# Kernel optimization log

Measured on AMD Instinct MI355X. Metric: run time of the kernel, lower is better.

## Reference

```python
import jax, jax.numpy as jnp
from jax import lax

D_MODEL = 1024
BATCH = 4
SEQ = 8192
DEPTH = 4

N_A = DEPTH // 2
N_B = DEPTH - N_A
N_MEM = 256
HEAD_DIM = 64
RWKV_HEADS = 12
RWKV_DIM = RWKV_HEADS * HEAD_DIM
MEM_HEADS = 4
MEM_DIM = MEM_HEADS * HEAD_DIM
MIX_WIDTH = RWKV_DIM + MEM_DIM
DECAY_LORA = 64
AAA_LORA = 64
MV_LORA = 32
GATE_LORA = 128
RWKV_IN = 3 * RWKV_DIM + DECAY_LORA + AAA_LORA + GATE_LORA
A_IN = RWKV_IN + MEM_DIM
RWKV_SPLITS = (RWKV_DIM, 2 * RWKV_DIM, 3 * RWKV_DIM, 3 * RWKV_DIM + DECAY_LORA,
               3 * RWKV_DIM + DECAY_LORA + AAA_LORA)
MLA_HEADS = 12
QK_NOPE = 64
QK_ROPE = 32
V_HEAD = 64
Q_LORA = 512
KV_LORA = 256
B_IN = Q_LORA + MEM_DIM
FFN_HIDDEN = ((8 * D_MODEL + 3 * 256 - 1) // (3 * 256)) * 256
ROPE_BASE = 10000.0
NORM_EPS = 1e-6
LNX_EPS = 64e-5
Q_BLOCK = 128


def rms_norm(x, g, eps=NORM_EPS):
    xf = x.astype(jnp.float32)
    y = xf * lax.rsqrt(jnp.mean(xf * xf, axis=-1, keepdims=True) + eps)
    return (y * g.astype(jnp.float32)).astype(x.dtype)


def token_shift(t):
    return jnp.pad(t, ((0, 0), (1, 0), (0, 0)))[:, :-1]


def l2_normalize(t):
    tf = t.astype(jnp.float32)
    n = jnp.sqrt(jnp.sum(tf * tf, axis=-1, keepdims=True))
    return (tf / jnp.maximum(n, 1e-12)).astype(t.dtype)


def head_group_norm(y, g, b):
    yf = y.astype(jnp.float32)
    mu = jnp.mean(yf, axis=-1, keepdims=True)
    var = jnp.mean(jnp.square(yf - mu), axis=-1, keepdims=True)
    out = (yf - mu) * lax.rsqrt(var + LNX_EPS)
    out = out * g.reshape(RWKV_HEADS, HEAD_DIM).astype(jnp.float32) + b.reshape(RWKV_HEADS, HEAD_DIM).astype(jnp.float32)
    return out.astype(y.dtype)


def swiglu(h, w_gu, w_down):
    gate, up = jnp.split(h @ w_gu, 2, axis=-1)
    return (jax.nn.silu(gate) * up) @ w_down


def rope_tables(positions):
    half = QK_ROPE // 2
    inv_freq = ROPE_BASE ** (-jnp.arange(half, dtype=jnp.float32) / half)
    ang = positions.astype(jnp.float32)[..., None] * inv_freq
    return jnp.cos(ang), jnp.sin(ang)


def rope(t, cos, sin):
    tf = t.astype(jnp.float32)
    t1, t2 = jnp.split(tf, 2, axis=-1)
    return jnp.concatenate([t1 * cos - t2 * sin, t2 * cos + t1 * sin], axis=-1).astype(t.dtype)


def rwkv7_scan(r, decay, k, v, a, b):
    dtype = r.dtype
    bsz, _, nh, n = r.shape
    seqs = tuple(jnp.moveaxis(t.astype(jnp.float32), 1, 0) for t in (r, decay, k, v, a, b))

    def step(state, inp):
        r_t, w_t, k_t, v_t, a_t, b_t = inp
        sa = jnp.einsum('bhvk,bhk->bhv', state, a_t)
        state = (state * w_t[:, :, None, :] + sa[..., None] * b_t[:, :, None, :]
                 + v_t[..., None] * k_t[:, :, None, :])
        return state, jnp.einsum('bhvk,bhk->bhv', state, r_t)

    s0 = jnp.zeros((bsz, nh, n, n), jnp.float32)
    _, ys = lax.scan(step, s0, seqs)
    return jnp.moveaxis(ys, 0, 1).astype(dtype)


def memory_attention(q, mem_n, w_kv):
    bsz, n_mem, _ = mem_n.shape
    mkv = mem_n @ w_kv
    mk = mkv[..., :MEM_DIM].reshape(bsz, n_mem, MEM_HEADS, HEAD_DIM)
    mv = mkv[..., MEM_DIM:].reshape(bsz, n_mem, MEM_HEADS, HEAD_DIM)
    s = jnp.einsum('bshd,bmhd->bhsm', q, mk, preferred_element_type=jnp.float32) * (HEAD_DIM ** -0.5)
    p = jax.nn.softmax(s, axis=-1).astype(mv.dtype)
    o = jnp.einsum('bhsm,bmhd->bshd', p, mv)
    return o.reshape(q.shape[0], q.shape[1], MEM_DIM)


def causal_mla_attention(q_nope, q_rope, k_nope, k_rope, v):
    bsz, s_len, nh, _ = q_nope.shape
    nb = s_len // Q_BLOCK
    key_pos = jnp.arange(s_len)
    scale = (QK_NOPE + QK_ROPE) ** -0.5

    def to_blocks(t):
        return jnp.moveaxis(t.reshape((bsz, nb, Q_BLOCK) + t.shape[2:]), 1, 0)

    def block(args):
        qn, qr, blk = args
        s = (jnp.einsum('bqhd,bkhd->bhqk', qn, k_nope, preferred_element_type=jnp.float32)
             + jnp.einsum('bqhd,bkd->bhqk', qr, k_rope, preferred_element_type=jnp.float32)) * scale
        q_pos = blk * Q_BLOCK + jnp.arange(Q_BLOCK)
        s = jnp.where(key_pos[None, :] <= q_pos[:, None], s, -jnp.inf)
        p = jax.nn.softmax(s, axis=-1).astype(v.dtype)
        return jnp.einsum('bhqk,bkhd->bqhd', p, v)

    out = lax.map(block, (to_blocks(q_nope), to_blocks(q_rope), jnp.arange(nb)))
    return jnp.moveaxis(out, 0, 1).reshape(bsz, s_len, nh * v.shape[-1])


def setup_inputs(seed: int = 0) -> dict:
    key = jax.random.key(seed)
    keys = iter(jax.random.split(key, 64))

    def nrm(shape, scale):
        return jax.random.normal(next(keys), shape, jnp.float32) * scale

    def gain(shape):
        return 1.0 + nrm(shape, 0.02)

    def unif(shape, lo, hi):
        return jax.random.uniform(next(keys), shape, jnp.float32, lo, hi)

    nv = max(N_A - 1, 0)
    qk_up = MLA_HEADS * (QK_NOPE + QK_ROPE)
    kv_up = MLA_HEADS * (QK_NOPE + V_HEAD)
    return {
        'x': nrm((BATCH, SEQ, D_MODEL), 1.0),
        'mem': nrm((BATCH, N_MEM, D_MODEL), 1.0),
        'positions': (jnp.arange(SEQ, dtype=jnp.int32)[None, :]
                      + jax.random.randint(next(keys), (BATCH, 1), 0, 1024, jnp.int32)),
        'mem_norm_g': gain((D_MODEL,)),
        'a_norm1_g': gain((N_A, D_MODEL)),
        'a_w_in': nrm((N_A, D_MODEL, A_IN), D_MODEL ** -0.5),
        'a_shift_mu': unif((N_A, RWKV_IN), 0.0, 1.0),
        'a_decay_up': nrm((N_A, DECAY_LORA, RWKV_DIM), 0.5 * DECAY_LORA ** -0.5),
        'a_decay_bias': unif((N_A, RWKV_DIM), -6.0, 0.5),
        'a_aaa_up': nrm((N_A, AAA_LORA, RWKV_DIM), AAA_LORA ** -0.5),
        'a_aaa_bias': nrm((N_A, RWKV_DIM), 0.1),
        'a_gate_up': nrm((N_A, GATE_LORA, RWKV_DIM), GATE_LORA ** -0.5),
        'a_k_k': 0.85 + nrm((N_A, RWKV_DIM), 0.05),
        'a_k_a': 1.0 + nrm((N_A, RWKV_DIM), 0.05),
        'a_r_k': nrm((N_A, RWKV_HEADS, HEAD_DIM), 0.1),
        'a_lnx_g': gain((N_A, RWKV_DIM)),
        'a_lnx_b': nrm((N_A, RWKV_DIM), 0.02),
        'a_mem_kv': nrm((N_A, D_MODEL, 2 * MEM_DIM), D_MODEL ** -0.5),
        'a_w_out': nrm((N_A, MIX_WIDTH, D_MODEL), MIX_WIDTH ** -0.5),
        'a_norm2_g': gain((N_A, D_MODEL)),
        'a_ffn_gu': nrm((N_A, D_MODEL, 2 * FFN_HIDDEN), D_MODEL ** -0.5),
        'a_ffn_down': nrm((N_A, FFN_HIDDEN, D_MODEL), FFN_HIDDEN ** -0.5),
        'vres_mu': unif((nv, D_MODEL), 0.0, 1.0),
        'vres_down': nrm((nv, D_MODEL, MV_LORA), D_MODEL ** -0.5),
        'vres_up': nrm((nv, MV_LORA, RWKV_DIM), MV_LORA ** -0.5),
        'vres_bias': nrm((nv, RWKV_DIM), 0.1),
        'kv_norm_g': gain((D_MODEL,)),
        'kv_w_down': nrm((D_MODEL, KV_LORA + QK_ROPE), D_MODEL ** -0.5),
        'kv_latent_g': gain((KV_LORA,)),
        'kv_w_up': nrm((KV_LORA, kv_up), KV_LORA ** -0.5),
        'b_norm1_g': gain((N_B, D_MODEL)),
        'b_w_in': nrm((N_B, D_MODEL, B_IN), D_MODEL ** -0.5),
        'b_q_norm_g': gain((N_B, Q_LORA)),
        'b_q_up': nrm((N_B, Q_LORA, qk_up), Q_LORA ** -0.5),
        'b_mem_kv': nrm((N_B, D_MODEL, 2 * MEM_DIM), D_MODEL ** -0.5),
        'b_w_out': nrm((N_B, MIX_WIDTH, D_MODEL), MIX_WIDTH ** -0.5),
        'b_norm2_g': gain((N_B, D_MODEL)),
        'b_ffn_gu': nrm((N_B, D_MODEL, 2 * FFN_HIDDEN), D_MODEL ** -0.5),
        'b_ffn_down': nrm((N_B, FFN_HIDDEN, D_MODEL), FFN_HIDDEN ** -0.5),
        'final_norm_g': gain((D_MODEL,)),
    }


def reference(x, mem, positions, mem_norm_g,
              a_norm1_g, a_w_in, a_shift_mu, a_decay_up, a_decay_bias, a_aaa_up, a_aaa_bias,
              a_gate_up, a_k_k, a_k_a, a_r_k, a_lnx_g, a_lnx_b, a_mem_kv, a_w_out, a_norm2_g,
              a_ffn_gu, a_ffn_down,
              vres_mu, vres_down, vres_up, vres_bias,
              kv_norm_g, kv_w_down, kv_latent_g, kv_w_up,
              b_norm1_g, b_w_in, b_q_norm_g, b_q_up, b_mem_kv, b_w_out, b_norm2_g,
              b_ffn_gu, b_ffn_down,
              final_norm_g):
    bsz, s_len, _ = x.shape

    def heads(t, nh):
        return t.reshape(bsz, s_len, nh, HEAD_DIM)

    mem_n = rms_norm(mem, mem_norm_g)
    cos, sin = rope_tables(positions)
    v_first = None
    k_nope = k_rope = v_mla = None

    for layer in range(DEPTH):
        if layer < N_A:
            i = layer
            h = rms_norm(x, a_norm1_g[i])
            proj = h @ a_w_in[i]
            p_tm, q_mem = proj[..., :RWKV_IN], proj[..., RWKV_IN:]
            p_tm = p_tm + (token_shift(p_tm) - p_tm) * a_shift_mu[i]
            r, k, v, d_lo, a_lo, g_lo = jnp.split(p_tm, RWKV_SPLITS, axis=-1)
            log_w = -jax.nn.softplus(-(a_decay_bias[i] + jnp.tanh(d_lo) @ a_decay_up[i])) - 0.5
            decay = jnp.exp(-jnp.exp(log_w.astype(jnp.float32)))
            lr = jax.nn.sigmoid(a_aaa_bias[i] + a_lo @ a_aaa_up[i])
            gate = jax.nn.sigmoid(g_lo) @ a_gate_up[i]
            if i == 0:
                v_first = v
            else:
                hv = h + (token_shift(h) - h) * vres_mu[i - 1]
                v = v + (v_first - v) * jax.nn.sigmoid(
                    vres_bias[i - 1] + (hv @ vres_down[i - 1]) @ vres_up[i - 1])
            kk = l2_normalize(heads(k * a_k_k[i], RWKV_HEADS))
            k = k * (1.0 + (lr - 1.0) * a_k_a[i])
            rh, kh, vh, lrh = (heads(t, RWKV_HEADS) for t in (r, k, v, lr))
            y = rwkv7_scan(rh, heads(decay, RWKV_HEADS), kh, vh, -kk, kk * lrh)
            y = head_group_norm(y, a_lnx_g[i], a_lnx_b[i])
            y = y + jnp.sum(rh * kh * a_r_k[i], axis=-1, keepdims=True) * vh
            y_mix = y.reshape(bsz, s_len, RWKV_DIM) * gate
            m = memory_attention(heads(q_mem, MEM_HEADS), mem_n, a_mem_kv[i])
            x = x + jnp.concatenate([y_mix, m], axis=-1) @ a_w_out[i]
            x = x + swiglu(rms_norm(x, a_norm2_g[i]), a_ffn_gu[i], a_ffn_down[i])
        else:
            j = layer - N_A
            if j == 0:
                hk = rms_norm(x, kv_norm_g)
                ckr = hk @ kv_w_down
                c_kv = rms_norm(ckr[..., :KV_LORA], kv_latent_g)
                k_rope = rope(ckr[..., KV_LORA:], cos, sin)
                kv = (c_kv @ kv_w_up).reshape(bsz, s_len, MLA_HEADS, QK_NOPE + V_HEAD)
                k_nope, v_mla = kv[..., :QK_NOPE], kv[..., QK_NOPE:]
            h = rms_norm(x, b_norm1_g[j])
            proj = h @ b_w_in[j]
            c_q = rms_norm(proj[..., :Q_LORA], b_q_norm_g[j])
            q_mem = proj[..., Q_LORA:]
            q = (c_q @ b_q_up[j]).reshape(bsz, s_len, MLA_HEADS, QK_NOPE + QK_ROPE)
            q_nope = q[..., :QK_NOPE]
            q_rope = rope(q[..., QK_NOPE:], cos[:, :, None, :], sin[:, :, None, :])
            o = causal_mla_attention(q_nope, q_rope, k_nope, k_rope, v_mla)
            m = memory_attention(heads(q_mem, MEM_HEADS), mem_n, b_mem_kv[j])
            x = x + jnp.concatenate([o, m], axis=-1) @ b_w_out[j]
            x = x + swiglu(rms_norm(x, b_norm2_g[j]), b_ffn_gu[j], b_ffn_down[j])

    return rms_norm(x, final_norm_g)
```

## Files before the change

kernel.hip:

```cpp
#include <hip/hip_runtime.h>
#include <hip/hip_cooperative_groups.h>
#include <cstdio>
#include <cstdint>
namespace cg = cooperative_groups;
#define PROBE_DUP 0

typedef unsigned short bf16_t;
typedef short bf16x8 __attribute__((ext_vector_type(8)));
typedef float f32x16 __attribute__((ext_vector_type(16)));
typedef _Float16 h8 __attribute__((ext_vector_type(8)));
typedef unsigned u32x4 __attribute__((ext_vector_type(4)));
typedef float f32x2 __attribute__((ext_vector_type(2)));
#define LAS __attribute__((address_space(3)))
typedef float f32x4 __attribute__((ext_vector_type(4)));

constexpr int T = 32768, S = 8192;
constexpr int LDP = 2944;
constexpr int LDS_BYTES = 73728 + 16;

constexpr size_t WS_WA = 0;
constexpr size_t WS_WF = WS_WA + 10485760;
constexpr size_t WS_H = WS_WF + 17825792;
constexpr size_t WS_P = WS_H + 67108864;
constexpr size_t WS_Z = WS_P + 192937984;
constexpr size_t ZSZ = 50331648;
constexpr size_t WS_LIN = WS_Z + 4 * ZSZ;
constexpr size_t WS_RK = WS_LIN + 20971520;
constexpr size_t WS_ROPE = WS_RK + 1572864;
constexpr size_t WS_KMEM = WS_ROPE + 4194304;
constexpr size_t WS_VTMEM = WS_KMEM + 524288;
constexpr size_t WS_MEMN = WS_VTMEM + 524288;
constexpr size_t WS_HALO = WS_MEMN + 2097152;
constexpr size_t WS_BAR = WS_HALO + 1507328;
constexpr size_t WS_END = WS_BAR + 16384;
constexpr size_t WS_KFULL = WS_Z;
constexpr size_t WS_VT = WS_KFULL + 75497472;
constexpr size_t WS_PROJB = WS_VT + 50331648;
constexpr size_t WS_QFULL = WS_P;
constexpr size_t WS_CQ = WS_QFULL + 75497472;
constexpr size_t WS_CKR = WS_CQ + 33554432;
constexpr size_t WS_CKV = WS_CKR + 50331648;
constexpr size_t A_WIN = 0, A_DEC = 3014656, A_AAA = 3063808, A_GATE = 3112960, A_VUP = 3211264, A_MKV = 3260416, A_WOUT = 3784704;
constexpr size_t B_WIN = 0, B_QUP = 786432, B_MKV = 1376256, B_WOUT = 1900544, B_KVD = 2949120, B_KVU = 3342336;
constexpr size_t F_GU = 0, F_DOWN = 5767168;

struct Params { const float* in[40]; float* out; char* ws; int ph_lo, ph_hi; };

__device__ __forceinline__ bf16_t f2bf(float f) { unsigned u = __float_as_uint(f); u += 0x7fffu + ((u >> 16) & 1u); return (bf16_t)(u >> 16); }
__device__ __forceinline__ unsigned pk2(float lo, float hi) { return (unsigned)f2bf(lo) | ((unsigned)f2bf(hi) << 16); }
__device__ __forceinline__ float bflo(unsigned u) { return __uint_as_float(u << 16); }
__device__ __forceinline__ float bfhi(unsigned u) { return __uint_as_float(u & 0xffff0000u); }
__device__ __forceinline__ float bf2f(bf16_t v) { return __uint_as_float((unsigned)v << 16); }
__device__ __forceinline__ float wave_sum(float v) {
#pragma unroll
    for (int o = 32; o; o >>= 1) v += __shfl_xor(v, o);
    return v;
}
template <int CTRL> __device__ __forceinline__ float dppmov(float x) { return __int_as_float(__builtin_amdgcn_update_dpp(0, __float_as_int(x), CTRL, 0xF, 0xF, true)); }
__device__ __forceinline__ float reduce16(float x) {
    x += dppmov<0xB1>(x); x += dppmov<0x4E>(x); x += dppmov<0x141>(x); x += dppmov<0x140>(x); return x;
}
__device__ __forceinline__ int opaque_tid() { int t = threadIdx.x; asm volatile("" : "+v"(t)); return t; }
__device__ __forceinline__ float sigmoidf_(float x) { return 1.f / (1.f + __expf(-x)); }

__device__ void rmsnorm_phase(const float* x, int nrows, const float* g1, bf16_t* o1, const float* g2, bf16_t* o2, float* of) {
    const int tid_ = opaque_tid(), lane = tid_ & 63, gw = blockIdx.x * 4 + (tid_ >> 6), nw = gridDim.x * 4;
    for (int row = gw; row < nrows; row += nw) {
        const float4* xr = (const float4*)(x + (size_t)row * 1024);
        float4 v[4]; float ss = 0.f;
#pragma unroll
        for (int i = 0; i < 4; ++i) { v[i] = xr[lane + 64 * i]; ss += v[i].x * v[i].x + v[i].y * v[i].y + v[i].z * v[i].z + v[i].w * v[i].w; }
        ss = wave_sum(ss);
        const float rs = rsqrtf(ss * (1.f / 1024.f) + 1e-6f);
#pragma unroll
        for (int i = 0; i < 4; ++i) {
            const float4 g = ((const float4*)g1)[lane + 64 * i];
            const float a = v[i].x * rs, b = v[i].y * rs, c = v[i].z * rs, d = v[i].w * rs;
            if (of) { float4 o; o.x = a * g.x; o.y = b * g.y; o.z = c * g.z; o.w = d * g.w; ((float4*)(of + (size_t)row * 1024))[lane + 64 * i] = o; }
            else {
                uint2 w; w.x = pk2(a * g.x, b * g.y); w.y = pk2(c * g.z, d * g.w);
                *(uint2*)(o1 + (size_t)row * 1024 + (lane + 64 * i) * 4) = w;
                if (o2) { const float4 h = ((const float4*)g2)[lane + 64 * i]; uint2 w2; w2.x = pk2(a * h.x, b * h.y); w2.y = pk2(c * h.z, d * h.w);
                    *(uint2*)(o2 + (size_t)row * 1024 + (lane + 64 * i) * 4) = w2; }
            }
        }
    }
}

struct ConvJob { const float* src; int ld; int ncols; int kvalid; bf16_t* dst; int dstK; int ngran; int swiglu; const float* rscale; int rsmode; };
__device__ void run_conv(const ConvJob& j, int& rot, char* smem, int vb, int G) {
#ifdef NO_CONV
    return;
#endif

    bf16_t* lds = (bf16_t*)smem;
    const int tid = opaque_tid(), nkt = j.dstK >> 6, units = j.ngran * nkt;
    for (int u = (vb + G - rot) % G; u < units; u += G) {
        const int g = u / nkt, kt = u - g * nkt, k0 = kt * 64;
        int col0 = j.swiglu ? ((g & 1) * 2816 + 32 * (g >> 1)) : 32 * g;
        const bool colok = (col0 + 32 <= j.ncols);
#pragma unroll
        for (int i = 0; i < 8; ++i) {
            const int kr = (tid >> 5) + 8 * i, c = tid & 31, k = k0 + kr;
            float v = 0.f;
            if (colok && k < j.kvalid) {
                v = j.src[(size_t)k * j.ld + col0 + c];
                if (j.rsmode == 1) v *= (1.f - j.rscale[k]); else if (j.rsmode == 2) v *= j.rscale[k];
            }
            lds[c * 72 + kr] = f2bf(v);
        }
        __syncthreads();
        { const int c = tid >> 3, kc = (tid & 7) * 8;
          const uint4 w = *(const uint4*)(lds + c * 72 + kc);
          *(uint4*)(j.dst + (size_t)(g * 32 + c) * j.dstK + k0 + kc) = w; }
        __syncthreads();
    }
    rot = (rot + units) % G;
}
__device__ bool get_conv_job(const Params& p, int kind, int L, int idx, ConvJob& c) {
    bf16_t* WA = (bf16_t*)(p.ws + WS_WA); bf16_t* WF = (bf16_t*)(p.ws + WS_WF);
    c.swiglu = 0; c.rscale = nullptr; c.rsmode = 0;
    if (kind == 1) {
        if (idx == 0) { c.src = (L < 2) ? p.in[20] + (size_t)L * 1024 * 5632 : p.in[37] + (size_t)(L - 2) * 1024 * 5632; c.ld = 5632; c.ncols = 5632; c.kvalid = 1024; c.dst = WF + F_GU; c.dstK = 1024; c.ngran = 176; c.swiglu = 1; return true; }
        if (idx == 1) { c.src = (L < 2) ? p.in[21] + (size_t)L * 2816 * 1024 : p.in[38] + (size_t)(L - 2) * 2816 * 1024; c.ld = 1024; c.ncols = 1024; c.kvalid = 2816; c.dst = WF + F_DOWN; c.dstK = 2816; c.ngran = 32; return true; }
        return false;
    }
    if (L < 2) {
        const int i = L;
        switch (idx) {
        case 0: c.src = p.in[5] + (size_t)i * 1024 * 2816; c.ld = 2816; c.ncols = 2816; c.kvalid = 1024; c.dst = WA + A_WIN; c.dstK = 1024; c.ngran = 88; return true;
        case 1: c.src = p.in[7] + (size_t)i * 64 * 768; c.ld = 768; c.ncols = 768; c.kvalid = 64; c.dst = WA + A_DEC; c.dstK = 64; c.ngran = 24; return true;
        case 2: c.src = p.in[9] + (size_t)i * 64 * 768; c.ld = 768; c.ncols = 768; c.kvalid = 64; c.dst = WA + A_AAA; c.dstK = 64; c.ngran = 24; return true;
        case 3: c.src = p.in[11] + (size_t)i * 128 * 768; c.ld = 768; c.ncols = 768; c.kvalid = 128; c.dst = WA + A_GATE; c.dstK = 128; c.ngran = 24; return true;
        case 4: c.src = p.in[17] + (size_t)i * 1024 * 512; c.ld = 512; c.ncols = 512; c.kvalid = 1024; c.dst = WA + A_MKV; c.dstK = 1024; c.ngran = 16; return true;
        case 5: c.src = p.in[18] + (size_t)i * 1024 * 1024; c.ld = 1024; c.ncols = 1024; c.kvalid = 1024; c.dst = WA + A_WOUT; c.dstK = 1024; c.ngran = 32; return true;
        }
        if (i == 0) return false;
        switch (idx) {
        case 6: c.src = p.in[23]; c.ld = 32; c.ncols = 32; c.kvalid = 1024; c.dst = WA + A_WIN + (size_t)2816 * 1024; c.dstK = 1024; c.ngran = 1; c.rscale = p.in[22]; c.rsmode = 1; return true;
        case 7: c.src = p.in[23]; c.ld = 32; c.ncols = 32; c.kvalid = 1024; c.dst = WA + A_WIN + (size_t)2848 * 1024; c.dstK = 1024; c.ngran = 1; c.rscale = p.in[22]; c.rsmode = 2; return true;
        case 8: c.src = p.in[23]; c.ld = 32; c.ncols = 0; c.kvalid = 1024; c.dst = WA + A_WIN + (size_t)2880 * 1024; c.dstK = 1024; c.ngran = 2; return true;
        case 9: c.src = p.in[24]; c.ld = 768; c.ncols = 768; c.kvalid = 32; c.dst = WA + A_VUP; c.dstK = 64; c.ngran = 24; return true;
        }
        return false;
    }
    const int j = L - 2;
    switch (idx) {
    case 0: c.src = p.in[31] + (size_t)j * 1024 * 768; c.ld = 768; c.ncols = 768; c.kvalid = 1024; c.dst = WA + B_WIN; c.dstK = 1024; c.ngran = 24; return true;
    case 1: c.src = p.in[33] + (size_t)j * 512 * 1152; c.ld = 1152; c.ncols = 1152; c.kvalid = 512; c.dst = WA + B_QUP; c.dstK = 512; c.ngran = 36; return true;
    case 2: c.src = p.in[34] + (size_t)j * 1024 * 512; c.ld = 512; c.ncols = 512; c.kvalid = 1024; c.dst = WA + B_MKV; c.dstK = 1024; c.ngran = 16; return true;
    case 3: c.src = p.in[35] + (size_t)j * 1024 * 1024; c.ld = 1024; c.ncols = 1024; c.kvalid = 1024; c.dst = WA + B_WOUT; c.dstK = 1024; c.ngran = 32; return true;
    }
    if (j != 0) return false;
    if (idx == 4) { c.src = p.in[27]; c.ld = 288; c.ncols = 288; c.kvalid = 1024; c.dst = WA + B_KVD; c.dstK = 1024; c.ngran = 12; return true; }
    if (idx == 5) { c.src = p.in[29]; c.ld = 1536; c.ncols = 1536; c.kvalid = 256; c.dst = WA + B_KVU; c.dstK = 256; c.ngran = 48; return true; }
    return false;
}

enum { E_BF16 = 0, E_F32, E_RESID, E_SWIGLU, E_DECAY, E_SIGB, E_KV, E_MEMKV, E_MULG };
struct Epi { void* o0; void* o1; const float* bias; const float* resid; int ldc; bf16_t* halo; };
struct GemmJob { const bf16_t* A; int lda; const bf16_t* W; int K, M, N, kind; Epi e; };

template <int E, int MI> __device__ __forceinline__ void epilogue(const f32x16 (&acc)[MI][2], int m0, int n0, int wm, int wn, int lane, const Epi& e) {
    const int half = lane >> 5, l31 = lane & 31;
    if (E == E_SWIGLU) {
        bf16_t* o = (bf16_t*)e.o0; const int col = (n0 >> 1) + wn * 32 + l31;
#pragma unroll
        for (int mi = 0; mi < MI; ++mi)
#pragma unroll
            for (int i = 0; i < 16; ++i) {
                const int row = m0 + wm * (MI * 32) + mi * 32 + 8 * (i >> 2) + 4 * half + (i & 3);
                const float g = acc[mi][0][i], u = acc[mi][1][i];
                o[(size_t)row * 2816 + col] = f2bf(g * sigmoidf_(g) * u);
            }
        return;
    }
#pragma unroll
    for (int mi = 0; mi < MI; ++mi)
#pragma unroll
        for (int ni = 0; ni < 2; ++ni) {
            const int col = n0 + wn * 64 + ni * 32 + l31;
            const int rbase = m0 + wm * (MI * 32) + mi * 32 + 4 * half;
            if (E == E_KV || E == E_MEMKV) {
                const bool isv = (E == E_KV) ? ((col & 127) >= 64) : (col >= 256);
                if (isv) {
#pragma unroll
                    for (int g = 0; g < 4; ++g) {
                        const int row = rbase + 8 * g;
                        uint2 w; w.x = pk2(acc[mi][ni][4 * g], acc[mi][ni][4 * g + 1]); w.y = pk2(acc[mi][ni][4 * g + 2], acc[mi][ni][4 * g + 3]);
                        size_t idx;
                        if (E == E_KV) { const int b = row >> 13, s = row & 8191, head = col >> 7, d = (col & 127) - 64; idx = ((size_t)(b * 12 + head) * 64 + d) * 8192 + s; }
                        else { const int b = row >> 8, mi_ = row & 255, head = (col - 256) >> 6, d = col & 63; idx = ((size_t)(b * 4 + head) * 64 + d) * 256 + mi_; }
                        *(uint2*)((bf16_t*)e.o1 + idx) = w;
                    }
                } else {
#pragma unroll
                    for (int i = 0; i < 16; ++i) {
                        const int row = rbase + 8 * (i >> 2) + (i & 3);
                        size_t idx;
                        if (E == E_KV) { const int b = row >> 13, s = row & 8191, head = col >> 7, c = col & 127; idx = ((size_t)(b * 12 + head) * 8192 + s) * 96 + c; }
                        else { const int b = row >> 8, mi_ = row & 255, head = col >> 6, d = col & 63; idx = ((size_t)(b * 4 + head) * 256 + mi_) * 64 + d; }
                        ((bf16_t*)e.o0)[idx] = f2bf(acc[mi][ni][i]);
                    }
                }
                continue;
            }
            float bias = 0.f;
            if (E == E_DECAY || E == E_SIGB) bias = e.bias[col];
#pragma unroll
            for (int i = 0; i < 16; ++i) {
                const int row = rbase + 8 * (i >> 2) + (i & 3);
                const float v = acc[mi][ni][i];
                const size_t idx = (size_t)row * e.ldc + col;
                if (E == E_BF16) {
                    const bf16_t b = f2bf(v);
                    ((bf16_t*)e.o0)[idx] = b;
                    if (e.halo && (row & 127) == 127) e.halo[(size_t)(row >> 7) * e.ldc + col] = b;
                } else if (E == E_F32) ((float*)e.o0)[idx] = v;
                else if (E == E_RESID) ((float*)e.o0)[idx] = e.resid[idx] + v;
                else if (E == E_DECAY) ((_Float16*)e.o0)[idx] = (_Float16)(0.60653066f * sigmoidf_(bias + v));
                else if (E == E_SIGB) ((bf16_t*)e.o0)[idx] = f2bf(sigmoidf_(bias + v));
                else if (E == E_MULG) { bf16_t* o = (bf16_t*)e.o0; o[idx] = f2bf(bf2f(o[idx]) * v); }
            }
        }
}

#define EPI_DISPATCH(MI_) switch (gj.kind) { \
        case E_BF16: epilogue<E_BF16, MI_>(acc, m0, n0, wm, wn, lane, e); break; \
        case E_F32: epilogue<E_F32, MI_>(acc, m0, n0, wm, wn, lane, e); break; \
        case E_RESID: epilogue<E_RESID, MI_>(acc, m0, n0, wm, wn, lane, e); break; \
        case E_SWIGLU: epilogue<E_SWIGLU, MI_>(acc, m0, n0, wm, wn, lane, e); break; \
        case E_DECAY: epilogue<E_DECAY, MI_>(acc, m0, n0, wm, wn, lane, e); break; \
        case E_SIGB: epilogue<E_SIGB, MI_>(acc, m0, n0, wm, wn, lane, e); break; \
        case E_KV: epilogue<E_KV, MI_>(acc, m0, n0, wm, wn, lane, e); break; \
        case E_MEMKV: epilogue<E_MEMKV, MI_>(acc, m0, n0, wm, wn, lane, e); break; \
        default: epilogue<E_MULG, MI_>(acc, m0, n0, wm, wn, lane, e); break; }

__device__ void gemm_job(const GemmJob& gj, int& rot, char* smem) {
    const bf16_t* A = gj.A; const bf16_t* W = gj.W; const int lda = gj.lda, K = gj.K, M = gj.M, N = gj.N; const Epi& e = gj.e;
#ifdef NO_GEMM
    return;
#endif

    const int tid = opaque_tid(), lane = tid & 63, wave = tid >> 6, wm = wave >> 1, wn = wave & 1;
    const int ntn = N >> 7, ntiles = (M >> 7) * ntn, KT = K >> 6, G = gridDim.x;
    bf16_t* sA = (bf16_t*)smem;
    bf16_t* sB = sA + 2 * 128 * 72;
    const int half = lane >> 5, l31 = lane & 31;
    const int bp = (blockIdx.x + G - rot) % G, xcd = bp & 7, li = bp >> 3, GL = G >> 3;
    const int mpx = (M >> 7) >> 3, mgsz = mpx < 8 ? mpx : 8, tpx = mpx * ntn, gsz = mgsz * ntn;
    for (int idx = li; idx < tpx; idx += GL) {
        const int grp = idx / gsz, rem = idx - grp * gsz, tn = rem / mgsz, tm = xcd * mpx + grp * mgsz + (rem - tn * mgsz), m0 = tm << 7, n0 = tn << 7;
        f32x16 acc[2][2];
#pragma unroll
        for (int a = 0; a < 2; ++a)
#pragma unroll
            for (int b = 0; b < 2; ++b)
#pragma unroll
                for (int i = 0; i < 16; ++i) acc[a][b][i] = 0.f;
        u32x4 ra[4], rb[4];
        const bf16_t* Ag = A + (size_t)(m0 + (tid >> 3)) * lda + (tid & 7) * 8;
        const bf16_t* Wg = W + (size_t)(n0 + (tid >> 3)) * K + (tid & 7) * 8;
#pragma unroll
        for (int i = 0; i < 4; ++i) { ra[i] = *(const u32x4*)(Ag + (size_t)(32 * i) * lda); rb[i] = *(const u32x4*)(Wg + (size_t)(32 * i) * K); }
        const int lofs = (tid >> 3) * 72 + (tid & 7) * 8;
#pragma unroll
        for (int i = 0; i < 4; ++i) { *(u32x4*)(sA + lofs + 32 * i * 72) = ra[i]; *(u32x4*)(sB + lofs + 32 * i * 72) = rb[i]; }
        if (KT > 1) {
#pragma unroll
            for (int i = 0; i < 4; ++i) { ra[i] = *(const u32x4*)(Ag + (size_t)(32 * i) * lda + 64); rb[i] = *(const u32x4*)(Wg + (size_t)(32 * i) * K + 64); }
        }
        __syncthreads();
        for (int kt = 0; kt < KT; ++kt) {
            const int buf = kt & 1;
            if (kt + 1 < KT) {
                bf16_t* da = sA + (buf ^ 1) * 128 * 72 + lofs; bf16_t* db = sB + (buf ^ 1) * 128 * 72 + lofs;
#pragma unroll
                for (int i = 0; i < 4; ++i) { *(u32x4*)(da + 32 * i * 72) = ra[i]; *(u32x4*)(db + 32 * i * 72) = rb[i]; }
            }
            if (kt + 2 < KT) {
#pragma unroll
                for (int i = 0; i < 4; ++i) { ra[i] = *(const u32x4*)(Ag + (size_t)(32 * i) * lda + (kt + 2) * 64); rb[i] = *(const u32x4*)(Wg + (size_t)(32 * i) * K + (kt + 2) * 64); }
            }
            const bf16_t* a_ = sA + buf * 128 * 72 + (wm * 64 + l31) * 72 + half * 8;
            const bf16_t* b_ = sB + buf * 128 * 72 + (wn * 64 + l31) * 72 + half * 8;
#define LDF(P_, O_) (*(const bf16x8*)((P_) + (O_)))
#define MFMA4(A0, A1, B0, B1) acc[0][0] = __builtin_amdgcn_mfma_f32_32x32x16_bf16(A0, B0, acc[0][0], 0, 0, 0); acc[0][1] = __builtin_amdgcn_mfma_f32_32x32x16_bf16(A0, B1, acc[0][1], 0, 0, 0); \
            acc[1][0] = __builtin_amdgcn_mfma_f32_32x32x16_bf16(A1, B0, acc[1][0], 0, 0, 0); acc[1][1] = __builtin_amdgcn_mfma_f32_32x32x16_bf16(A1, B1, acc[1][1], 0, 0, 0);
            __builtin_amdgcn_sched_barrier(0);
            bf16x8 fa0 = LDF(a_, 0), fb0 = LDF(b_, 0), fb1 = LDF(b_, 32 * 72), fa1 = LDF(a_, 32 * 72);
            bf16x8 ga0 = LDF(a_, 16), gb0 = LDF(b_, 16), gb1 = LDF(b_, 32 * 72 + 16), ga1 = LDF(a_, 32 * 72 + 16);
            __builtin_amdgcn_sched_barrier(0);
            MFMA4(fa0, fa1, fb0, fb1)
            fa0 = LDF(a_, 32); fb0 = LDF(b_, 32); fb1 = LDF(b_, 32 * 72 + 32); fa1 = LDF(a_, 32 * 72 + 32);
            __builtin_amdgcn_sched_barrier(0);
            MFMA4(ga0, ga1, gb0, gb1)
            ga0 = LDF(a_, 48); gb0 = LDF(b_, 48); gb1 = LDF(b_, 32 * 72 + 48); ga1 = LDF(a_, 32 * 72 + 48);
            __builtin_amdgcn_sched_barrier(0);
            MFMA4(fa0, fa1, fb0, fb1)
            MFMA4(ga0, ga1, gb0, gb1)
#undef LDF
#undef MFMA4
            __syncthreads();
        }
        EPI_DISPATCH(2)
    }
    rot = (rot + 8 * (tpx % GL)) % G;
}

__device__ void gemm_job256(const GemmJob& gj, int& rot, char* smem) {
#ifdef NO_GEMM
    return;
#endif
    const bf16_t* A = gj.A; const bf16_t* W = gj.W; const int lda = gj.lda, K = gj.K, M = gj.M, N = gj.N; const Epi& e = gj.e;
    const int tid = opaque_tid(), lane = tid & 63, wave = tid >> 6, wm = wave >> 1, wn = wave & 1;
    const int ntn = N >> 7, ntiles = (M >> 8) * ntn, KT = K >> 5, G = gridDim.x;
    bf16_t* sA = (bf16_t*)smem;
    bf16_t* sB = sA + 2 * 256 * 40;
    const int half = lane >> 5, l31 = lane & 31;
    for (int t = (blockIdx.x + G - rot) % G; t < ntiles; t += G) {
        const int tm = t / ntn, tn = t - tm * ntn, m0 = tm << 8, n0 = tn << 7;
        f32x16 acc[4][2];
#pragma unroll
        for (int a = 0; a < 4; ++a)
#pragma unroll
            for (int b = 0; b < 2; ++b)
#pragma unroll
                for (int i = 0; i < 16; ++i) acc[a][b][i] = 0.f;
        u32x4 ra[4], rb[2];
        const bf16_t* Ag = A + (size_t)(m0 + (tid >> 2)) * lda + (tid & 3) * 8;
        const bf16_t* Wg = W + (size_t)(n0 + (tid >> 2)) * K + (tid & 3) * 8;
#pragma unroll
        for (int i = 0; i < 4; ++i) ra[i] = *(const u32x4*)(Ag + (size_t)(64 * i) * lda);
#pragma unroll
        for (int i = 0; i < 2; ++i) rb[i] = *(const u32x4*)(Wg + (size_t)(64 * i) * K);
        const int lofs = (tid >> 2) * 40 + (tid & 3) * 8;
#pragma unroll
        for (int i = 0; i < 4; ++i) *(u32x4*)(sA + lofs + 64 * i * 40) = ra[i];
#pragma unroll
        for (int i = 0; i < 2; ++i) *(u32x4*)(sB + lofs + 64 * i * 40) = rb[i];
        __syncthreads();
        for (int kt = 0; kt < KT; ++kt) {
            const int buf = kt & 1;
            if (kt + 1 < KT) {
#pragma unroll
                for (int i = 0; i < 4; ++i) ra[i] = *(const u32x4*)(Ag + (size_t)(64 * i) * lda + (kt + 1) * 32);
#pragma unroll
                for (int i = 0; i < 2; ++i) rb[i] = *(const u32x4*)(Wg + (size_t)(64 * i) * K + (kt + 1) * 32);
            }
            const bf16_t* a_ = sA + buf * 256 * 40 + (wm * 128 + l31) * 40 + half * 8;
            const bf16_t* b_ = sB + buf * 128 * 40 + (wn * 64 + l31) * 40 + half * 8;
#pragma unroll
            for (int kk = 0; kk < 2; ++kk) {
                bf16x8 af[4], bfr[2];
#pragma unroll
                for (int mi = 0; mi < 4; ++mi) af[mi] = *(const bf16x8*)(a_ + mi * 32 * 40 + kk * 16);
#pragma unroll
                for (int ni = 0; ni < 2; ++ni) bfr[ni] = *(const bf16x8*)(b_ + ni * 32 * 40 + kk * 16);
#pragma unroll
                for (int mi = 0; mi < 4; ++mi)
#pragma unroll
                    for (int ni = 0; ni < 2; ++ni) acc[mi][ni] = __builtin_amdgcn_mfma_f32_32x32x16_bf16(af[mi], bfr[ni], acc[mi][ni], 0, 0, 0);
            }
            if (kt + 1 < KT) {
                bf16_t* da = sA + (buf ^ 1) * 256 * 40 + lofs; bf16_t* db = sB + (buf ^ 1) * 128 * 40 + lofs;
#pragma unroll
                for (int i = 0; i < 4; ++i) *(u32x4*)(da + 64 * i * 40) = ra[i];
#pragma unroll
                for (int i = 0; i < 2; ++i) *(u32x4*)(db + 64 * i * 40) = rb[i];
            }
            __syncthreads();
        }
        switch (gj.kind) {
        case E_BF16: epilogue<E_BF16, 4>(acc, m0, n0, wm, wn, lane, e); break;
        case E_RESID: epilogue<E_RESID, 4>(acc, m0, n0, wm, wn, lane, e); break;
        case E_SWIGLU: epilogue<E_SWIGLU, 4>(acc, m0, n0, wm, wn, lane, e); break;
        default: epilogue<E_KV, 4>(acc, m0, n0, wm, wn, lane, e); break;
        }
    }
    rot = (rot + ntiles) % G;
}

template <int DQK, bool CAUSAL>
__device__ void attn_phase(const bf16_t* Q, int ldq, int qcol0, const bf16_t* Kb, size_t k_bh_stride, const bf16_t* VT, size_t vt_bh_stride, int vt_ld,
                           int nheads, int nkeys, const float* rope, float scl, bf16_t* O, int ldo, int ocol0, int& rot, char* smem, int vb, int G) {
#ifdef NO_ATTN
    return;
#endif

    constexpr int KS = DQK + 8, NKK = DQK / 16, KCH = DQK / 8, NKL = (64 * KCH) / 256;
    const int tid = opaque_tid(), lane = tid & 63, wave = tid >> 6, half = lane >> 5, l31 = lane & 31;
    bf16_t* sK = (bf16_t*)smem;
    bf16_t* sV = sK + 2 * 64 * KS;
    const int nbh = 4 * nheads, upx = (nbh >> 3) * 64;
    const int bp = (vb + G - rot) % G, xcd = bp & 7, li = bp >> 3, GL = G >> 3;
    for (int idx = li; idx < upx; idx += GL) {
        const int hr = idx >> 6, qi = idx & 63, qb = (hr & 1) ? 63 - qi : qi, bh = xcd + 8 * hr, b = bh / nheads, h = bh - b * nheads;
        const int q0 = qb * 128 + wave * 32, q = q0 + l31;
        const size_t tokq = (size_t)b * S + q;
        bf16x8 qf[NKK];
        { const bf16_t* qp = Q + tokq * ldq + qcol0 + h * DQK + half * 8;
#pragma unroll
          for (int kk = 0; kk < NKK; ++kk) qf[kk] = *(const bf16x8*)(qp + kk * 16); }
        if (rope) {
            const float* rp = rope + tokq * 32 + half * 8;
            const float4 c0 = *(const float4*)rp, c1 = *(const float4*)(rp + 4), s0 = *(const float4*)(rp + 16), s1 = *(const float4*)(rp + 20);
            u32x4 qa = __builtin_bit_cast(u32x4, qf[NKK - 2]), qb_ = __builtin_bit_cast(u32x4, qf[NKK - 1]);
#define ROT2(D, CA, SA, CB, SB) { const float x1l = bflo(qa[D]), x1h = bfhi(qa[D]), x2l = bflo(qb_[D]), x2h = bfhi(qb_[D]); \
              qa[D] = pk2(x1l * CA - x2l * SA, x1h * CB - x2h * SB); qb_[D] = pk2(x2l * CA + x1l * SA, x2h * CB + x1h * SB); }
            ROT2(0, c0.x, s0.x, c0.y, s0.y) ROT2(1, c0.z, s0.z, c0.w, s0.w) ROT2(2, c1.x, s1.x, c1.y, s1.y) ROT2(3, c1.z, s1.z, c1.w, s1.w)
#undef ROT2
            qf[NKK - 2] = __builtin_bit_cast(bf16x8, qa); qf[NKK - 1] = __builtin_bit_cast(bf16x8, qb_);
        }
        const int ntiles = CAUSAL ? (qb * 2 + 2) : (nkeys >> 6);
        f32x16 o[2];
#pragma unroll
        for (int a = 0; a < 2; ++a)
#pragma unroll
            for (int i = 0; i < 16; ++i) o[a][i] = 0.f;
        float m = -1e30f, l = 0.f;
        const bf16_t* Kg = Kb + (size_t)bh * k_bh_stride;
        const bf16_t* Vg = VT + (size_t)bh * vt_bh_stride + (size_t)(tid >> 3) * vt_ld + (tid & 7) * 8;
        u32x4 rk[NKL], rv[2];
#pragma unroll
        for (int i = 0; i < NKL; ++i) rk[i] = *(const u32x4*)(Kg + (size_t)(tid + 256 * i) * 8);
#pragma unroll
        for (int i = 0; i < 2; ++i) rv[i] = *(const u32x4*)(Vg + (size_t)(32 * i) * vt_ld);
#pragma unroll
        for (int i = 0; i < NKL; ++i) { const int c = tid + 256 * i; *(u32x4*)(sK + (c / KCH) * KS + (c % KCH) * 8) = rk[i]; }
#pragma unroll
        for (int i = 0; i < 2; ++i) *(u32x4*)(sV + ((tid >> 3) + 32 * i) * 72 + (tid & 7) * 8) = rv[i];
        __syncthreads();
        for (int kt = 0; kt < ntiles; ++kt) {
            const int buf = kt & 1;
            if (kt + 1 < ntiles) {
#pragma unroll
                for (int i = 0; i < NKL; ++i) rk[i] = *(const u32x4*)(Kg + (size_t)(kt + 1) * 64 * DQK + (size_t)(tid + 256 * i) * 8);
#pragma unroll
                for (int i = 0; i < 2; ++i) rv[i] = *(const u32x4*)(Vg + (size_t)(32 * i) * vt_ld + (kt + 1) * 64);
            }
            if (!CAUSAL || kt * 64 <= q0 + 31) {
                const bf16_t* kb_ = sK + buf * 64 * KS + l31 * KS + half * 8;
                const bf16_t* vb_ = sV + buf * 64 * 72 + l31 * 72 + 4 * half;
                f32x16 s[2];
                bf16x8 kf0[NKK], kf1[NKK];
                __builtin_amdgcn_sched_barrier(0);
#pragma unroll
                for (int kk = 0; kk < NKK; ++kk) kf0[kk] = *(const bf16x8*)(kb_ + kk * 16);
#pragma unroll
                for (int kk = 0; kk < NKK; ++kk) kf1[kk] = *(const bf16x8*)(kb_ + 32 * KS + kk * 16);
                __builtin_amdgcn_sched_barrier(0);
#pragma unroll
                for (int i = 0; i < 16; ++i) { s[0][i] = 0.f; s[1][i] = 0.f; }
#pragma unroll
                for (int kk = 0; kk < NKK; ++kk) s[0] = __builtin_amdgcn_mfma_f32_32x32x16_bf16(kf0[kk], qf[kk], s[0], 0, 0, 0);
#pragma unroll
                for (int kk = 0; kk < NKK; ++kk) s[1] = __builtin_amdgcn_mfma_f32_32x32x16_bf16(kf1[kk], qf[kk], s[1], 0, 0, 0);
                uint2 vfr[2][2][2][2];
#pragma unroll
                for (int kb = 0; kb < 2; ++kb)
#pragma unroll
                    for (int g = 0; g < 2; ++g)
#pragma unroll
                        for (int db = 0; db < 2; ++db) {
                            const bf16_t* vp = vb_ + db * 32 * 72 + kb * 32 + 16 * g;
                            vfr[kb][g][db][0] = *(const uint2*)vp; vfr[kb][g][db][1] = *(const uint2*)(vp + 8);
                        }
                __builtin_amdgcn_sched_barrier(0);
                if (CAUSAL && kt * 64 + 63 > q0) {
#pragma unroll
                    for (int kb = 0; kb < 2; ++kb)
#pragma unroll
                        for (int i = 0; i < 16; ++i) { const int key = kt * 64 + kb * 32 + 8 * (i >> 2) + 4 * half + (i & 3); if (key > q) s[kb][i] = -1e30f; }
                }
                float mx = s[0][0];
#pragma unroll
                for (int kb = 0; kb < 2; ++kb)
#pragma unroll
                    for (int i = 0; i < 16; ++i) mx = fmaxf(mx, s[kb][i]);
                mx = fmaxf(mx, __shfl_xor(mx, 32));
                const float mn = fmaxf(m, mx), alpha = exp2f((m - mn) * scl), mc = mn * scl;
                m = mn;
                float ls = 0.f;
#pragma unroll
                for (int kb = 0; kb < 2; ++kb)
#pragma unroll
                    for (int i = 0; i < 16; ++i) { const float pv = exp2f(s[kb][i] * scl - mc); s[kb][i] = pv; ls += pv; }
                l = l * alpha + ls;
#pragma unroll
                for (int a = 0; a < 2; ++a)
#pragma unroll
                    for (int i = 0; i < 16; ++i) o[a][i] *= alpha;
#pragma unroll
                for (int kb = 0; kb < 2; ++kb)
#pragma unroll
                    for (int g = 0; g < 2; ++g) {
                        u32x4 pu;
#pragma unroll
                        for (int j = 0; j < 4; ++j) pu[j] = pk2(s[kb][8 * g + 2 * j], s[kb][8 * g + 2 * j + 1]);
                        const bf16x8 pf = __builtin_bit_cast(bf16x8, pu);
#pragma unroll
                        for (int db = 0; db < 2; ++db) {
                            u32x4 vu; vu[0] = vfr[kb][g][db][0].x; vu[1] = vfr[kb][g][db][0].y; vu[2] = vfr[kb][g][db][1].x; vu[3] = vfr[kb][g][db][1].y;
                            o[db] = __builtin_amdgcn_mfma_f32_32x32x16_bf16(__builtin_bit_cast(bf16x8, vu), pf, o[db], 0, 0, 0);
                        }
                    }
            }
            if (kt + 1 < ntiles) {
                bf16_t* dk = sK + (buf ^ 1) * 64 * KS; bf16_t* dv = sV + (buf ^ 1) * 64 * 72;
#pragma unroll
                for (int i = 0; i < NKL; ++i) { const int c = tid + 256 * i; *(u32x4*)(dk + (c / KCH) * KS + (c % KCH) * 8) = rk[i]; }
#pragma unroll
                for (int i = 0; i < 2; ++i) *(u32x4*)(dv + ((tid >> 3) + 32 * i) * 72 + (tid & 7) * 8) = rv[i];
            }
            __syncthreads();
        }
        l += __shfl_xor(l, 32);
        const float inv = 1.f / l;
        bf16_t* op = O + tokq * ldo + ocol0 + h * 64 + 4 * half;
#pragma unroll
        for (int db = 0; db < 2; ++db)
#pragma unroll
            for (int g = 0; g < 4; ++g) {
                uint2 w; w.x = pk2(o[db][4 * g] * inv, o[db][4 * g + 1] * inv); w.y = pk2(o[db][4 * g + 2] * inv, o[db][4 * g + 3] * inv);
                *(uint2*)(op + db * 32 + 8 * g) = w;
            }
    }
    rot = (rot + 8 * (upx % GL)) % G;
}

__device__ void lora_in_phase(const Params& p, int layer) {
#ifdef NO_LIN
    return;
#endif

    const bf16_t* P = (const bf16_t*)(p.ws + WS_P); bf16_t* LIN = (bf16_t*)(p.ws + WS_LIN);
    const float* mu = p.in[6] + (size_t)layer * 2560 + 2304;
    const int tid_ = opaque_tid(), lane = tid_ & 63, gw = blockIdx.x * 4 + (tid_ >> 6), nw = gridDim.x * 4;
    const float4 m4 = *(const float4*)(mu + lane * 4);
    for (int tok = gw; tok < T; tok += nw) {
        const int s = tok & (S - 1);
        const uint2 c = *(const uint2*)(P + (size_t)tok * LDP + 2304 + lane * 4);
        uint2 pv; pv.x = 0; pv.y = 0;
        if (s) pv = *(const uint2*)(P + (size_t)(tok - 1) * LDP + 2304 + lane * 4);
        float v0 = bflo(c.x), v1 = bfhi(c.x), v2 = bflo(c.y), v3 = bfhi(c.y);
        v0 += (bflo(pv.x) - v0) * m4.x; v1 += (bfhi(pv.x) - v1) * m4.y; v2 += (bflo(pv.y) - v2) * m4.z; v3 += (bfhi(pv.y) - v3) * m4.w;
        if (lane < 16) { v0 = tanhf(v0); v1 = tanhf(v1); v2 = tanhf(v2); v3 = tanhf(v3); }
        else if (lane >= 32) { v0 = sigmoidf_(v0); v1 = sigmoidf_(v1); v2 = sigmoidf_(v2); v3 = sigmoidf_(v3); }
        uint2 w; w.x = pk2(v0, v1); w.y = pk2(v2, v3);
        *(uint2*)(LIN + (size_t)tok * 320 + lane * 4) = w;
        if (layer == 1) {
            float vd = 0.f;
            if (lane < 32) { vd = bf2f(P[(size_t)tok * LDP + 2816 + lane]); if (s) vd += bf2f(P[(size_t)(tok - 1) * LDP + 2848 + lane]); }
            LIN[(size_t)tok * 320 + 256 + lane] = f2bf(vd);
        }
    }
}

__device__ void prep_phase(const Params& p, int layer) {
#ifdef NO_PREP
    return;
#endif

    bf16_t* P = (bf16_t*)(p.ws + WS_P);
    bf16_t* Z2 = (bf16_t*)(p.ws + WS_Z + ZSZ);
    bf16_t* Z3 = (bf16_t*)(p.ws + WS_Z + 2 * ZSZ);
    bf16_t* Z4 = (bf16_t*)(p.ws + WS_Z + 3 * ZSZ);
    const bf16_t* HALO = (const bf16_t*)(p.ws + WS_HALO);
    float* RK = (float*)(p.ws + WS_RK);
    const float* mu = p.in[6] + (size_t)layer * 2560;
    const float* kkw = p.in[12] + (size_t)layer * 768; const float* kaw = p.in[13] + (size_t)layer * 768; const float* rkw = p.in[14] + (size_t)layer * 768;
    const int tid = opaque_tid(), tokl = tid >> 4, cg4 = (tid & 15) * 4;
    for (int u = blockIdx.x; u < 256 * 12; u += gridDim.x) {
        const int mt = u / 12, h = u - mt * 12, m0 = mt * 128, hc = h * 64 + cg4;
        const float4 mur = *(const float4*)(mu + hc), muk = *(const float4*)(mu + 768 + hc), muv = *(const float4*)(mu + 1536 + hc);
        const float4 kkw4 = *(const float4*)(kkw + hc), kaw4 = *(const float4*)(kaw + hc), rkw4 = *(const float4*)(rkw + hc);
        for (int it = 7; it >= 0; --it) {
            const int tok = m0 + it * 16 + tokl, s = tok & (S - 1);
            bf16_t* pr = P + (size_t)tok * LDP + hc;
            const uint2 cr = *(const uint2*)pr, ck = *(const uint2*)(pr + 768), cv = *(const uint2*)(pr + 1536);
            uint2 qr, qk, qv; qr.x = qr.y = qk.x = qk.y = qv.x = qv.y = 0;
            if (s) {
                const bf16_t* pp = (it == 0 && tokl == 0) ? (HALO + (size_t)(mt - 1) * LDP + hc) : (P + (size_t)(tok - 1) * LDP + hc);
                qr = *(const uint2*)pp; qk = *(const uint2*)(pp + 768); qv = *(const uint2*)(pp + 1536);
            }
            const size_t zi = (size_t)tok * 768 + hc;
            const uint2 lr2 = *(const uint2*)(Z2 + zi);
            uint2 vs2, vf2; vs2.x = vs2.y = vf2.x = vf2.y = 0;
            if (layer == 1) { vs2 = *(const uint2*)(Z3 + zi); vf2 = *(const uint2*)(Z4 + zi); }
            __syncthreads();
            float r[4] = {bflo(cr.x), bfhi(cr.x), bflo(cr.y), bfhi(cr.y)}, k[4] = {bflo(ck.x), bfhi(ck.x), bflo(ck.y), bfhi(ck.y)}, v[4] = {bflo(cv.x), bfhi(cv.x), bflo(cv.y), bfhi(cv.y)};
            const float rp[4] = {bflo(qr.x), bfhi(qr.x), bflo(qr.y), bfhi(qr.y)}, kp[4] = {bflo(qk.x), bfhi(qk.x), bflo(qk.y), bfhi(qk.y)}, vp[4] = {bflo(qv.x), bfhi(qv.x), bflo(qv.y), bfhi(qv.y)};
            const float mr[4] = {mur.x, mur.y, mur.z, mur.w}, mk[4] = {muk.x, muk.y, muk.z, muk.w}, mv[4] = {muv.x, muv.y, muv.z, muv.w};
            const float lr[4] = {bflo(lr2.x), bfhi(lr2.x), bflo(lr2.y), bfhi(lr2.y)};
            const float vs[4] = {bflo(vs2.x), bfhi(vs2.x), bflo(vs2.y), bfhi(vs2.y)}, vf[4] = {bflo(vf2.x), bfhi(vf2.x), bflo(vf2.y), bfhi(vf2.y)};
            const float kkw_[4] = {kkw4.x, kkw4.y, kkw4.z, kkw4.w}, kaw_[4] = {kaw4.x, kaw4.y, kaw4.z, kaw4.w}, rkw_[4] = {rkw4.x, rkw4.y, rkw4.z, rkw4.w};
            float kk[4], n2 = 0.f, rks = 0.f, bb[4];
#pragma unroll
            for (int j = 0; j < 4; ++j) {
                r[j] += (rp[j] - r[j]) * mr[j]; k[j] += (kp[j] - k[j]) * mk[j]; v[j] += (vp[j] - v[j]) * mv[j];
                if (layer == 1) v[j] += (vf[j] - v[j]) * vs[j];
                kk[j] = k[j] * kkw_[j]; n2 += kk[j] * kk[j];
                k[j] = k[j] * (1.f + (lr[j] - 1.f) * kaw_[j]);
                rks += r[j] * k[j] * rkw_[j];
            }
            n2 = reduce16(n2); rks = reduce16(rks);
            const float inv = 1.f / fmaxf(sqrtf(n2), 1e-12f);
#pragma unroll
            for (int j = 0; j < 4; ++j) { kk[j] *= inv; bb[j] = kk[j] * lr[j]; }
            uint2 w;
            w.x = pk2(r[0], r[1]); w.y = pk2(r[2], r[3]); *(uint2*)pr = w;
            w.x = pk2(k[0], k[1]); w.y = pk2(k[2], k[3]); *(uint2*)(pr + 768) = w;
            w.x = pk2(v[0], v[1]); w.y = pk2(v[2], v[3]); *(uint2*)(pr + 1536) = w;
            if (layer == 0) *(uint2*)(Z4 + zi) = w;
            w.x = pk2(bb[0], bb[1]); w.y = pk2(bb[2], bb[3]); *(uint2*)(Z2 + zi) = w;
            w.x = pk2(kk[0], kk[1]); w.y = pk2(kk[2], kk[3]); *(uint2*)(Z3 + zi) = w;
            if ((tid & 15) == 0) RK[(size_t)tok * 12 + h] = rks;
        }
        __syncthreads();
    }
}

__device__ void scan_phase(const Params& p, char* smem) {
#ifdef NO_SCAN
    return;
#endif

    const bf16_t* P = (const bf16_t*)(p.ws + WS_P);
    const _Float16* E = (const _Float16*)(p.ws + WS_Z);
    const bf16_t* Bv = (const bf16_t*)(p.ws + WS_Z + ZSZ);
    const bf16_t* KK = (const bf16_t*)(p.ws + WS_Z + 2 * ZSZ);
    bf16_t* Y = (bf16_t*)(p.ws + WS_H);
    float* sW = (float*)smem; float* sK = sW + 2048; float* sA = sK + 2048; float* sB = sA + 2048; float* sR = sB + 2048; float* sV = sR + 2048; float* sY = sV + 512; float* sYp = sY + 512;
    const int tid = opaque_tid(), lane = tid & 63, wave = tid >> 6, row = wave * 4 + (lane >> 4), kg = lane & 15;
    const int st_l = tid >> 3, c8 = (tid & 7) * 8;
    for (int u = blockIdx.x; u < 192; u += gridDim.x) {
        const int b = u / 48, h = (u % 48) >> 2, qt = u & 3;
        const size_t tok0 = (size_t)b * S;
        f32x2 S01 = {0.f, 0.f}, S23 = {0.f, 0.f};
        struct SR { u32x4 r, k, a, b, v; h8 e; };
        SR RA, RB; RA.v = (u32x4){0u, 0u, 0u, 0u}; RB.v = RA.v;
        auto gload = [&](SR& R_, int ch) {
            u32x4& gr = R_.r; u32x4& gk = R_.k; u32x4& ga = R_.a; u32x4& gb = R_.b; u32x4& gv = R_.v; h8& ge = R_.e;
            const size_t tok = tok0 + ch * 32 + st_l;
            gr = *(const u32x4*)(P + tok * LDP + h * 64 + c8);
            gk = *(const u32x4*)(P + tok * LDP + 768 + h * 64 + c8);
            ga = *(const u32x4*)(KK + tok * 768 + h * 64 + c8);
            gb = *(const u32x4*)(Bv + tok * 768 + h * 64 + c8);
            ge = *(const h8*)(E + tok * 768 + h * 64 + c8);
            if (tid < 64) { const size_t tk = tok0 + ch * 32 + (tid >> 1); gv = *(const u32x4*)(P + tk * LDP + 1536 + h * 64 + qt * 16 + (tid & 1) * 8); }
        };
        auto st4 = [&](float* dst, const u32x4& g) {
            f32x4 a, c; a[0] = bflo(g[0]); a[1] = bfhi(g[0]); a[2] = bflo(g[1]); a[3] = bfhi(g[1]); c[0] = bflo(g[2]); c[1] = bfhi(g[2]); c[2] = bflo(g[3]); c[3] = bfhi(g[3]);
            *(f32x4*)dst = a; *(f32x4*)(dst + 4) = c;
        };
        gload(RA, 0); gload(RB, 1);
        auto body = [&](SR& R_, int ch) {
            u32x4& gr = R_.r; u32x4& gk = R_.k; u32x4& ga = R_.a; u32x4& gb = R_.b; u32x4& gv = R_.v; h8& ge = R_.e;
            {
                const int o = st_l * 64 + c8;
                st4(sR + o, gr); st4(sK + o, gk); st4(sA + o, ga); st4(sB + o, gb);
                float4 a, c; a.x = __expf(-(float)ge[0]); a.y = __expf(-(float)ge[1]); a.z = __expf(-(float)ge[2]); a.w = __expf(-(float)ge[3]);
                c.x = __expf(-(float)ge[4]); c.y = __expf(-(float)ge[5]); c.z = __expf(-(float)ge[6]); c.w = __expf(-(float)ge[7]);
                *(float4*)(sW + o) = a; *(float4*)(sW + o + 4) = c;
                if (tid < 64) st4(sV + (tid >> 1) * 16 + (tid & 1) * 8, gv);
            }
            __syncthreads();
            if (ch + 2 < 256) gload(R_, ch + 2);
            {
                unsigned a_cur = (unsigned)(size_t)(LAS char*)(sW + kg * 4), v_cur = (unsigned)(size_t)(LAS char*)(sV + row);
                f32x4 w0, k0, a0, b0, r0, w1, k1, a1, b1, r1, w2, k2, a2, b2, r2, w3, k3, a3, b3, r3; float v0, v1, v2, v3;
#define SCAN_LOAD(W, K, A, B, R, V, AD, VD) asm volatile("ds_read_b128 %0, %6\n\tds_read_b128 %1, %6 offset:8192\n\tds_read_b128 %2, %6 offset:16384\n\tds_read_b128 %3, %6 offset:24576\n\tds_read_b128 %4, %6 offset:32768\n\tds_read_b32 %5, %7" \
                    : "=&v"(W), "=&v"(K), "=&v"(A), "=&v"(B), "=&v"(R), "=&v"(V) : "v"(AD), "v"(VD) : "memory")
#define SCAN_WAIT(W, K, A, B, R, V, DEP) asm volatile("s_waitcnt lgkmcnt(6)" : "+v"(W), "+v"(K), "+v"(A), "+v"(B), "+v"(R), "+v"(V), "+v"(DEP) :: "memory")
#define SCAN_WAIT0(W, K, A, B, R, V, DEP) asm volatile("s_waitcnt lgkmcnt(0)" : "+v"(W), "+v"(K), "+v"(A), "+v"(B), "+v"(R), "+v"(V), "+v"(DEP) :: "memory")
#define SCAN_STEP(W, K, A, B, R, V, YV) { \
                    f32x2 t = S01 * (f32x2){A[0], A[1]}; t = __builtin_elementwise_fma(S23, (f32x2){A[2], A[3]}, t); \
                    const float d = reduce16(t[0] + t[1]); const f32x2 sa2 = {-d, -d}, v2_ = {V, V}; \
                    const f32x2 u01 = __builtin_elementwise_fma(sa2, (f32x2){B[0], B[1]}, v2_ * (f32x2){K[0], K[1]}); \
                    const f32x2 u23 = __builtin_elementwise_fma(sa2, (f32x2){B[2], B[3]}, v2_ * (f32x2){K[2], K[3]}); \
                    S01 = __builtin_elementwise_fma(S01, (f32x2){W[0], W[1]}, u01); S23 = __builtin_elementwise_fma(S23, (f32x2){W[2], W[3]}, u23); \
                    f32x2 y2 = S01 * (f32x2){R[0], R[1]}; y2 = __builtin_elementwise_fma(S23, (f32x2){R[2], R[3]}, y2); \
                    YV = y2[0] + y2[1]; }
                SCAN_LOAD(w0, k0, a0, b0, r0, v0, a_cur, v_cur);
                { const unsigned an = a_cur + 256, vn = v_cur + 64; SCAN_LOAD(w1, k1, a1, b1, r1, v1, an, vn); }
                float yv = 0.f;
                float* ypw = sYp + row * 16 + kg;
#pragma unroll 1
                for (int q = 0; q < 8; ++q) {
                    const int sb = (q & 3) * 4;
                    SCAN_WAIT(w0, k0, a0, b0, r0, v0, yv);
                    { const unsigned an = a_cur + 512, vn = v_cur + 128; SCAN_LOAD(w2, k2, a2, b2, r2, v2, an, vn); }
                    SCAN_STEP(w0, k0, a0, b0, r0, v0, yv)
                    ypw[sb * 256] = yv;
                    SCAN_WAIT(w1, k1, a1, b1, r1, v1, yv);
                    { const unsigned an = a_cur + 768, vn = v_cur + 192; SCAN_LOAD(w3, k3, a3, b3, r3, v3, an, vn); }
                    SCAN_STEP(w1, k1, a1, b1, r1, v1, yv)
                    ypw[(sb + 1) * 256] = yv;
                    SCAN_WAIT(w2, k2, a2, b2, r2, v2, yv);
                    a_cur += 1024; v_cur += 256;
                    SCAN_LOAD(w0, k0, a0, b0, r0, v0, a_cur, v_cur);
                    SCAN_STEP(w2, k2, a2, b2, r2, v2, yv)
                    ypw[(sb + 2) * 256] = yv;
                    SCAN_WAIT(w3, k3, a3, b3, r3, v3, yv);
                    { const unsigned an = a_cur + 256, vn = v_cur + 64; SCAN_LOAD(w1, k1, a1, b1, r1, v1, an, vn); }
                    SCAN_STEP(w3, k3, a3, b3, r3, v3, yv)
                    ypw[(sb + 3) * 256] = yv;
                    if ((q & 3) == 3) {
                        const int hh = q >> 2, stp = lane >> 2, rw_ = wave * 4 + (lane & 3);
                        const f32x4* pp = (const f32x4*)(sYp + stp * 256 + rw_ * 16);
                        const f32x4 q0 = pp[0], q1 = pp[1], q2 = pp[2], q3 = pp[3];
                        const float ysum = ((q0[0] + q0[1]) + (q0[2] + q0[3])) + ((q1[0] + q1[1]) + (q1[2] + q1[3])) + ((q2[0] + q2[1]) + (q2[2] + q2[3])) + ((q3[0] + q3[1]) + (q3[2] + q3[3]));
                        sY[(hh * 16 + stp) * 16 + rw_] = ysum;
                    }
                }
                SCAN_WAIT0(w0, k0, a0, b0, r0, v0, yv);
                SCAN_WAIT0(w1, k1, a1, b1, r1, v1, yv);
#undef SCAN_WAIT0
#undef SCAN_LOAD
#undef SCAN_WAIT
#undef SCAN_STEP
            }
            __syncthreads();
            if (tid < 64) {
                const float* yp = sY + (tid >> 1) * 16 + (tid & 1) * 8;
                const float4 a = *(const float4*)yp, c = *(const float4*)(yp + 4);
                uint4 w; w.x = pk2(a.x, a.y); w.y = pk2(a.z, a.w); w.z = pk2(c.x, c.y); w.w = pk2(c.z, c.w);
                *(uint4*)(Y + (tok0 + ch * 32 + (tid >> 1)) * 1024 + h * 64 + qt * 16 + (tid & 1) * 8) = w;
            }
        };
#pragma unroll 1
        for (int ch = 0; ch < 256; ch += 2) { body(RA, ch); body(RB, ch + 1); }
        __syncthreads();
    }
}

__device__ void post_phase(const Params& p, int layer) {
#ifdef NO_POST
    return;
#endif

    bf16_t* H = (bf16_t*)(p.ws + WS_H); const bf16_t* P = (const bf16_t*)(p.ws + WS_P); const float* RK = (const float*)(p.ws + WS_RK);
    const float* lg = p.in[15] + (size_t)layer * 768; const float* lb = p.in[16] + (size_t)layer * 768;
    const int tid = opaque_tid(), cg4 = (tid & 15) * 4;
    const int npairs = T * 12;
    for (int pr = blockIdx.x * 16 + (tid >> 4); pr < npairs; pr += gridDim.x * 16) {
        const int tok = pr / 12, h = pr - tok * 12, hc = h * 64 + cg4;
        bf16_t* yp = H + (size_t)tok * 1024 + hc;
        const uint2 y2 = *(const uint2*)yp, v2 = *(const uint2*)(P + (size_t)tok * LDP + 1536 + hc);
        const float y[4] = {bflo(y2.x), bfhi(y2.x), bflo(y2.y), bfhi(y2.y)}, v[4] = {bflo(v2.x), bfhi(v2.x), bflo(v2.y), bfhi(v2.y)};
        const float mean = reduce16((y[0] + y[1]) + (y[2] + y[3])) * (1.f / 64.f);
        float q = 0.f;
#pragma unroll
        for (int j = 0; j < 4; ++j) { const float d = y[j] - mean; q += d * d; }
        const float rstd = rsqrtf(reduce16(q) * (1.f / 64.f) + 64e-5f);
        const float rk = RK[(size_t)tok * 12 + h];
        const float4 g4 = *(const float4*)(lg + hc), b4 = *(const float4*)(lb + hc);
        const float g[4] = {g4.x, g4.y, g4.z, g4.w}, bb[4] = {b4.x, b4.y, b4.z, b4.w};
        float o[4];
#pragma unroll
        for (int j = 0; j < 4; ++j) o[j] = (y[j] - mean) * rstd * g[j] + bb[j] + rk * v[j];
        uint2 w; w.x = pk2(o[0], o[1]); w.y = pk2(o[2], o[3]);
        *(uint2*)yp = w;
    }
}

__device__ void subnorm_phase(const Params& p, int j) {
#ifdef NO_SUB
    return;
#endif

    const bf16_t* PB = (const bf16_t*)(p.ws + WS_PROJB); bf16_t* CQ = (bf16_t*)(p.ws + WS_CQ);
    const float* CKR = (const float*)(p.ws + WS_CKR); bf16_t* CKV = (bf16_t*)(p.ws + WS_CKV); bf16_t* KF = (bf16_t*)(p.ws + WS_KFULL);
    const float* rope = (const float*)(p.ws + WS_ROPE);
    const float* gq = p.in[32] + (size_t)j * 512; const float* gl = p.in[28];
    const int tid_ = opaque_tid(), lane = tid_ & 63, gw = blockIdx.x * 4 + (tid_ >> 6), nw = gridDim.x * 4;
    for (int tok = gw; tok < T; tok += nw) {
        {
            const uint4 c = *(const uint4*)(PB + (size_t)tok * 768 + lane * 8);
            float v[8] = {bflo(c.x), bfhi(c.x), bflo(c.y), bfhi(c.y), bflo(c.z), bfhi(c.z), bflo(c.w), bfhi(c.w)};
            float ss = 0.f;
#pragma unroll
            for (int i = 0; i < 8; ++i) ss += v[i] * v[i];
            ss = wave_sum(ss);
            const float rs = rsqrtf(ss * (1.f / 512.f) + 1e-6f);
            const float4 g0 = *(const float4*)(gq + lane * 8), g1 = *(const float4*)(gq + lane * 8 + 4);
            uint4 w; w.x = pk2(v[0] * rs * g0.x, v[1] * rs * g0.y); w.y = pk2(v[2] * rs * g0.z, v[3] * rs * g0.w);
            w.z = pk2(v[4] * rs * g1.x, v[5] * rs * g1.y); w.w = pk2(v[6] * rs * g1.z, v[7] * rs * g1.w);
            *(uint4*)(CQ + (size_t)tok * 512 + lane * 8) = w;
        }
        if (j == 0) {
            const float4 c = *(const float4*)(CKR + (size_t)tok * 384 + lane * 4);
            float ss = c.x * c.x + c.y * c.y + c.z * c.z + c.w * c.w;
            ss = wave_sum(ss);
            const float rs = rsqrtf(ss * (1.f / 256.f) + 1e-6f);
            const float4 g = *(const float4*)(gl + lane * 4);
            uint2 w; w.x = pk2(c.x * rs * g.x, c.y * rs * g.y); w.y = pk2(c.z * rs * g.z, c.w * rs * g.w);
            *(uint2*)(CKV + (size_t)tok * 256 + lane * 4) = w;
            const int i = lane & 15, hg = lane >> 4;
            const float x1 = CKR[(size_t)tok * 384 + 256 + i], x2 = CKR[(size_t)tok * 384 + 272 + i];
            const float cs = rope[(size_t)tok * 32 + i], sn = rope[(size_t)tok * 32 + 16 + i];
            const bf16_t o1 = f2bf(x1 * cs - x2 * sn), o2 = f2bf(x2 * cs + x1 * sn);
            const int b = tok >> 13, s = tok & (S - 1);
#pragma unroll
            for (int hh = 0; hh < 3; ++hh) {
                bf16_t* kp = KF + ((size_t)(b * 12 + hg * 3 + hh) * S + s) * 96 + 64 + i;
                kp[0] = o1; kp[16] = o2;
            }
        }
    }
}

__device__ void rope_phase(const Params& p) {
    const int* pos = (const int*)p.in[2]; float* rope = (float*)(p.ws + WS_ROPE);
    for (int idx = blockIdx.x * 256 + threadIdx.x; idx < T * 16; idx += gridDim.x * 256) {
        const int tok = idx >> 4, i = idx & 15;
        const float invf = powf(10000.f, -(float)i / 16.f);
        const float ang = (float)pos[tok] * invf;
        rope[(size_t)tok * 32 + i] = cosf(ang); rope[(size_t)tok * 32 + 16 + i] = sinf(ang);
    }
}

__device__ bool get_gemm_job(const Params& p, int ph, int jn, GemmJob& g) {
    char* ws = p.ws;
    bf16_t* WA = (bf16_t*)(ws + WS_WA); bf16_t* WF = (bf16_t*)(ws + WS_WF); bf16_t* H = (bf16_t*)(ws + WS_H); bf16_t* P = (bf16_t*)(ws + WS_P);
    bf16_t* LIN = (bf16_t*)(ws + WS_LIN); bf16_t* KMEM = (bf16_t*)(ws + WS_KMEM); bf16_t* VTMEM = (bf16_t*)(ws + WS_VTMEM); bf16_t* MEMN = (bf16_t*)(ws + WS_MEMN);
    g.M = T; g.e.o1 = nullptr; g.e.bias = nullptr; g.e.resid = nullptr; g.e.halo = nullptr; g.e.ldc = 0;
    const bool rw = ph < 25;
    const int L = rw ? (ph - 1) / 12 : 2 + (ph - 25) / 9, r = rw ? (ph - 1) % 12 : (ph - 25) % 9;
    const int r_wout = rw ? 8 : 5, r_gu = rw ? 10 : 7, r_down = rw ? 11 : 8;
    if (r == r_wout) { if (jn) return false; g.A = H; g.lda = 1024; g.W = WA + (rw ? A_WOUT : B_WOUT); g.K = 1024; g.N = 1024; g.kind = E_RESID; g.e.o0 = p.out; g.e.resid = (L == 0) ? p.in[0] : p.out; g.e.ldc = 1024; return true; }
    if (r == r_gu) { if (jn) return false; g.A = H; g.lda = 1024; g.W = WF + F_GU; g.K = 1024; g.N = 5632; g.kind = E_SWIGLU; g.e.o0 = P; g.e.ldc = 2816; return true; }
    if (r == r_down) { if (jn) return false; g.A = P; g.lda = 2816; g.W = WF + F_DOWN; g.K = 2816; g.N = 1024; g.kind = E_RESID; g.e.o0 = p.out; g.e.resid = p.out; g.e.ldc = 1024; return true; }
    if (r == 1 && jn == 1) { g.A = MEMN; g.lda = 1024; g.W = WA + (rw ? A_MKV : B_MKV); g.K = 1024; g.M = 1024; g.N = 512; g.kind = E_MEMKV; g.e.o0 = KMEM; g.e.o1 = VTMEM; return true; }
    if (rw) {
        const int i = L;
        if (r == 1 && jn == 0) { g.A = H; g.lda = 1024; g.W = WA + A_WIN; g.K = 1024; g.N = (i == 1) ? 2944 : 2816; g.kind = E_BF16; g.e.o0 = P; g.e.ldc = LDP; g.e.halo = (bf16_t*)(ws + WS_HALO); return true; }
        if (r == 3) {
            if (jn == 0) { g.A = LIN; g.lda = 320; g.W = WA + A_DEC; g.K = 64; g.N = 768; g.kind = E_DECAY; g.e.o0 = ws + WS_Z; g.e.bias = p.in[8] + (size_t)i * 768; g.e.ldc = 768; return true; }
            if (jn == 1) { g.A = LIN + 64; g.lda = 320; g.W = WA + A_AAA; g.K = 64; g.N = 768; g.kind = E_SIGB; g.e.o0 = ws + WS_Z + ZSZ; g.e.bias = p.in[10] + (size_t)i * 768; g.e.ldc = 768; return true; }
            if (jn == 2 && i == 1) { g.A = LIN + 256; g.lda = 320; g.W = WA + A_VUP; g.K = 64; g.N = 768; g.kind = E_SIGB; g.e.o0 = ws + WS_Z + 2 * ZSZ; g.e.bias = p.in[25]; g.e.ldc = 768; return true; }
            return false;
        }
        if (r == 7 && jn == 0) { g.A = LIN + 128; g.lda = 320; g.W = WA + A_GATE; g.K = 128; g.N = 768; g.kind = E_MULG; g.e.o0 = H; g.e.ldc = 1024; return true; }
        return false;
    }
    const int j = L - 2;
    if (r == 1) {
        if (jn == 0) { g.A = H; g.lda = 1024; g.W = WA + B_WIN; g.K = 1024; g.N = 768; g.kind = E_BF16; g.e.o0 = ws + WS_PROJB; g.e.ldc = 768; return true; }
        if (jn == 2 && j == 0) { g.A = (bf16_t*)(ws + WS_QFULL); g.lda = 1024; g.W = WA + B_KVD; g.K = 1024; g.N = 384; g.kind = E_F32; g.e.o0 = ws + WS_CKR; g.e.ldc = 384; return true; }
        return false;
    }
    if (r == 3) {
        if (jn == 0) { g.A = (bf16_t*)(ws + WS_CQ); g.lda = 512; g.W = WA + B_QUP; g.K = 512; g.N = 1152; g.kind = E_BF16; g.e.o0 = ws + WS_QFULL; g.e.ldc = 1152; return true; }
        if (jn == 1 && j == 0) { g.A = (bf16_t*)(ws + WS_CKV); g.lda = 256; g.W = WA + B_KVU; g.K = 256; g.N = 1536; g.kind = E_KV; g.e.o0 = ws + WS_KFULL; g.e.o1 = ws + WS_VT; return true; }
        return false;
    }
    return false;
}

__device__ void run_phase(const Params& p, int ph, char* smem) {
    char* ws = p.ws;
    bf16_t* H = (bf16_t*)(ws + WS_H);
    const float MEMSCL = 0.125f * 1.4426950408889634f, MLASCL = 0.10206207261596575f * 1.4426950408889634f;
    int rot = 0;
    const bool rw = ph >= 1 && ph < 25, mla = ph >= 25 && ph < 43;
    const int L = rw ? (ph - 1) / 12 : (mla ? 2 + (ph - 25) / 9 : 0), r = rw ? (ph - 1) % 12 : (mla ? (ph - 25) % 9 : -1);
    {
        const float* x = nullptr; int nrows = T; const float* g1 = nullptr; bf16_t* o1 = H; const float* g2 = nullptr; bf16_t* o2 = nullptr; float* of = nullptr;
        if (ph == 0) { x = p.in[1]; nrows = 1024; g1 = p.in[3]; o1 = (bf16_t*)(ws + WS_MEMN); }
        else if (ph == 43) { x = p.out; g1 = p.in[39]; of = p.out; }
        else if (rw && r == 0) { x = (L == 0) ? p.in[0] : p.out; g1 = p.in[4] + (size_t)L * 1024; }
        else if (rw && r == 9) { x = p.out; g1 = p.in[19] + (size_t)L * 1024; }
        else if (mla && r == 0) { x = p.out; g1 = p.in[30] + (size_t)(L - 2) * 1024; if (L == 2) { g2 = p.in[26]; o2 = (bf16_t*)(ws + WS_QFULL); } }
        else if (mla && r == 6) { x = p.out; g1 = p.in[36] + (size_t)(L - 2) * 1024; }
        if (x) rmsnorm_phase(x, nrows, g1, o1, g2, o2, of);
    }
    if (ph == 0) rope_phase(p);
    int cvb = blockIdx.x, cVG = gridDim.x;
    {
        int kind = -1, CL = 0;
        if (ph == 0) { kind = 0; CL = 0; }
        else if ((rw || mla) && r == 0) { kind = 1; CL = L; }
        else if (rw && r == 9) { kind = 0; CL = L + 1; }
        else if (mla && r == 6 && L == 2) { kind = 0; CL = 3; }
        const int GG = gridDim.x; const bool split = rw && r == 5 && GG >= 256;
        if (rw && r == 0) kind = -1;
        if (rw && r == 5) { kind = 1; CL = L; }
        if (split && GG == 512) { const int b_ = blockIdx.x; cvb = (b_ >= 192 && b_ < 256) ? b_ - 192 : (b_ >= 448 ? b_ - 384 : -1); cVG = 128; }
        else { cvb = split ? (int)blockIdx.x - 192 : (int)blockIdx.x; cVG = split ? GG - 192 : GG; }
        if (kind >= 0 && cvb >= 0) { ConvJob c; for (int idx = 0; get_conv_job(p, kind, CL, idx, c); ++idx) run_conv(c, rot, smem, cvb, cVG); }
    }
    { GemmJob g; for (int jn = 0; jn < 3; ++jn) if (get_gemm_job(p, ph, jn, g)) { gemm_job(g, rot, smem); } }
    if (((rw && r == 5) || (mla && r == 3)) && cvb >= 0) {
        const bf16_t* Q = rw ? (const bf16_t*)(ws + WS_P) : (const bf16_t*)(ws + WS_PROJB);
        attn_phase<64, false>(Q, rw ? LDP : 768, rw ? 2560 : 512, (const bf16_t*)(ws + WS_KMEM), 256 * 64, (const bf16_t*)(ws + WS_VTMEM), 64 * 256, 256, 4, 256, nullptr, MEMSCL, H, 1024, 768, rot, smem, cvb, cVG);
    }
    if (mla && r == 4)
        attn_phase<96, true>((const bf16_t*)(ws + WS_QFULL), 1152, 0, (const bf16_t*)(ws + WS_KFULL), (size_t)S * 96, (const bf16_t*)(ws + WS_VT), (size_t)64 * S, S, 12, S, (const float*)(ws + WS_ROPE), MLASCL, H, 1024, 0, rot, smem, blockIdx.x, gridDim.x);
    if (rw && r == 2) lora_in_phase(p, L);
    if (rw && r == 4) prep_phase(p, L);
    if (rw && r == 5 && (blockIdx.x < 192 || cVG == (int)gridDim.x)) scan_phase(p, smem);
    if (rw && r == 6) post_phase(p, L);
    if (mla && r == 2) subnorm_phase(p, L - 2);
}

#define XB_TMO      128
#define XB_XCNT(j)  (256  + 64 * (j))
#define XB_XSUB(j)  (1280 + 64 * (j))
#define XB_XGEN(j)  (2304 + 64 * (j))
#define XB_TOP      3328
#define XB_TOPGEN   3392
#define XCD_BAR_WORDS 3456
#define XB_SPIN_CAP (1u << 18)
__device__ __forceinline__ unsigned xb_ld(unsigned* p)              { return __hip_atomic_load(p, __ATOMIC_RELAXED, __HIP_MEMORY_SCOPE_AGENT); }
__device__ __forceinline__ unsigned xb_add(unsigned* p, unsigned v) { return __hip_atomic_fetch_add(p, v, __ATOMIC_RELAXED, __HIP_MEMORY_SCOPE_AGENT); }
__device__ __forceinline__ unsigned xb_xcc_id() { return (unsigned)__builtin_amdgcn_s_getreg((3 << 11) | 20) & 0xFu; }
#define XB_SPIN(cond, bar) do { unsigned _sp = 0; while (cond) { __builtin_amdgcn_s_sleep(1); \
    if ((++_sp & 255u) == 0u) { if (xb_ld(&(bar)[XB_TMO])) break; if (_sp > XB_SPIN_CAP) { atomicAdd(&(bar)[XB_TMO], 1u); break; } } } } while (0)
struct XcdBarrier { unsigned* bar; unsigned x; volatile LAS unsigned* st; };
__device__ __forceinline__ XcdBarrier xcd_barrier_post(unsigned* bar, volatile LAS unsigned* st) {
    XcdBarrier b; b.bar = bar; b.x = xb_xcc_id(); b.st = st;
    if (threadIdx.x == 0) (void)xb_add(&bar[XB_XCNT(b.x)], 1u);
    return b;
}
__device__ __forceinline__ void xcd_barrier_complete(unsigned* bar, unsigned x, unsigned& nloc, unsigned& nx) {
    const unsigned G = gridDim.x * gridDim.y * gridDim.z;
    unsigned sum, cnt, mine, sp = 0u;
    for (;;) {
        sum = 0u; cnt = 0u; mine = 0u;
#pragma unroll
        for (unsigned j = 0; j < 16; ++j) { const unsigned c = xb_ld(&bar[XB_XCNT(j)]); sum += c; cnt += (c > 0u) ? 1u : 0u; mine = (j == x) ? c : mine; }
        if (sum == G) break;
        __builtin_amdgcn_s_sleep(1);
        if ((++sp & 255u) == 0u) { if (xb_ld(&bar[XB_TMO])) break; if (sp > XB_SPIN_CAP) { atomicAdd(&bar[XB_TMO], 1u); break; } }
    }
    nloc = mine > 0u ? mine : 1u; nx = cnt > 0u ? cnt : 1u;
}
__device__ __forceinline__ void xcd_barrier(const XcdBarrier& b) {
    asm volatile("s_waitcnt vmcnt(0)" ::: "memory");
    __syncthreads();
    if (threadIdx.x == 0) {
        unsigned* bar = b.bar;
        __builtin_amdgcn_s_waitcnt(0);
        unsigned nloc = b.st[0], nx = b.st[1];
        if (nloc == 0u) { xcd_barrier_complete(bar, b.x, nloc, nx); b.st[0] = nloc; b.st[1] = nx; }
        const unsigned old = xb_add(&bar[XB_XSUB(b.x)], 1u);
        const unsigned gen = old / nloc;
        if (old + 1u == (gen + 1u) * nloc) {
            __builtin_amdgcn_fence(__ATOMIC_RELEASE, "agent");
            asm volatile("s_waitcnt vmcnt(0)" ::: "memory");
            const unsigned og = xb_add(&bar[XB_TOP], 1u);
            const unsigned tg = og / nx;
            if (og + 1u == (tg + 1u) * nx) xb_add(&bar[XB_TOPGEN], 1u);
            else XB_SPIN(xb_ld(&bar[XB_TOPGEN]) == tg, bar);
            __builtin_amdgcn_fence(__ATOMIC_ACQUIRE, "agent");
            xb_add(&bar[XB_XGEN(b.x)], 1u);
            asm volatile("s_waitcnt vmcnt(0)" ::: "memory");
        } else {
            XB_SPIN(xb_ld(&bar[XB_XGEN(b.x)]) == gen, bar);
            __builtin_amdgcn_fence(__ATOMIC_ACQUIRE, "agent");
            asm volatile("s_waitcnt vmcnt(0)" ::: "memory");
        }
    }
    __syncthreads();
}

__global__ void __launch_bounds__(256, 2) yoco_mega(Params p) {
    extern __shared__ __attribute__((aligned(16))) char smem[];
    cg::grid_group grid = cg::this_grid();
    volatile LAS unsigned* st = (volatile LAS unsigned*)((LAS char*)smem + 73728);
    if (threadIdx.x == 0) { st[0] = 0u; st[1] = 0u; }
    __syncthreads();
    const XcdBarrier xb = xcd_barrier_post((unsigned*)(p.ws + WS_BAR), st);
    if (p.ph_lo < 0) grid.sync();
    for (int ph = p.ph_lo; ph < p.ph_hi; ++ph) {
        int nrep = 1;
#if PROBE_DUP
        {
            const bool rw = ph >= 1 && ph < 25, mla = ph >= 25 && ph < 43;
            const int r = rw ? (ph - 1) % 12 : (mla ? (ph - 25) % 9 : -1);
            if ((PROBE_DUP & 1) && rw && r == 5) nrep = 2;
            if ((PROBE_DUP & 2) && ((rw && r == 10) || (mla && r == 7))) nrep = 2;
            if ((PROBE_DUP & 4) && mla && r == 4) nrep = 2;
            if ((PROBE_DUP & 8) && rw && r == 3) nrep = 2;
            if ((PROBE_DUP & 16) && ((rw && (r == 0 || r == 9)) || (mla && (r == 0 || r == 6)))) nrep = 2;
            if ((PROBE_DUP & 32) && ((rw && r == 2) || (mla && (r == 2 || r == 3)))) nrep = 2;
        }
#endif
        for (int rep = 0; rep < nrep; ++rep) {
            run_phase(p, ph, smem);
            if (rep + 1 < nrep || ph + 1 < p.ph_hi) xcd_barrier(xb);
        }
    }
}

#ifndef PROBE_DUP
#define PROBE_DUP 0
#endif
#ifndef MULTI_LAUNCH
#define MULTI_LAUNCH 0
#endif

extern "C" void kernel_launch(void* const* d_in, const int* in_sizes, int n_in, void* d_out, int out_size, void* d_ws, size_t ws_size, hipStream_t stream) {
    static int grid_blocks = 0;
    if (!grid_blocks) {
        int dev = 0, cus = 0, per_cu = 0;
        hipGetDevice(&dev);
        hipDeviceGetAttribute(&cus, hipDeviceAttributeMultiprocessorCount, dev);
        hipFuncSetAttribute((const void*)yoco_mega, hipFuncAttributeMaxDynamicSharedMemorySize, LDS_BYTES);
        hipOccupancyMaxActiveBlocksPerMultiprocessor(&per_cu, (const void*)yoco_mega, 256, LDS_BYTES);
        if (per_cu < 1) per_cu = 1;
        if (per_cu > 2) per_cu = 2;
        grid_blocks = cus * per_cu;
        if (ws_size < WS_END) fprintf(stderr, "kernel_launch: workspace too small: %zu < %zu\n", ws_size, (size_t)WS_END);
        if (n_in != 40) fprintf(stderr, "kernel_launch: expected 40 inputs, got %d\n", n_in);
    }
    Params p{};
    for (int i = 0; i < 40; ++i) p.in[i] = (const float*)d_in[i];
    p.out = (float*)d_out; p.ws = (char*)d_ws;
#if MULTI_LAUNCH
    for (int ph = 0; ph < 44; ++ph) {
        p.ph_lo = ph; p.ph_hi = ph + 1;
        hipLaunchKernelGGL(yoco_mega, dim3(grid_blocks), dim3(256), LDS_BYTES, stream, p);
    }
#else
    p.ph_lo = 0; p.ph_hi = 44;
    (void)hipMemsetAsync((char*)d_ws + WS_BAR, 0, 16384, stream);
    void* args[] = {&p};
    hipError_t e = hipLaunchCooperativeKernel((const void*)yoco_mega, dim3(grid_blocks), dim3(256), args, LDS_BYTES, stream);
    if (e != hipSuccess) fprintf(stderr, "cooperative launch failed: %s (grid %d)\n", hipGetErrorString(e), grid_blocks);
#endif
}
```

Baseline: 10.58 ms.

## Switch megakernel to 512-thread blocks with 256x256 GEMM tiles and restructured scan

Moves the persistent megakernel from two 256-thread blocks per CU to one 512-thread block per CU with doubled LDS. GEMMs now use a single 256x256 tile path with eight waves, replacing the separate 128x128 and 256x128 variants, so each staged operand is reused across more output. The RWKV scan is split into compute and staging roles with double-buffered chunks, and the split conv/attention scheduling is dropped. Every phase is re-indexed for the new thread count. The risks are lower occupancy, higher register pressure, and idle waves on GEMMs whose N is not a multiple of 256.

```diff
diff --git a/kernel.hip b/kernel.hip
--- a/kernel.hip
+++ b/kernel.hip
@@ -16,7 +16,9 @@
 
 constexpr int T = 32768, S = 8192;
 constexpr int LDP = 2944;
-constexpr int LDS_BYTES = 73728 + 16;
+constexpr int NT = 512, NWV = 8;
+constexpr int LDS_MAIN = 147456;
+constexpr int LDS_BYTES = LDS_MAIN + 16;
 
 constexpr size_t WS_WA = 0;
 constexpr size_t WS_WF = WS_WA + 10485760;
@@ -51,10 +53,12 @@
 __device__ __forceinline__ float bflo(unsigned u) { return __uint_as_float(u << 16); }
 __device__ __forceinline__ float bfhi(unsigned u) { return __uint_as_float(u & 0xffff0000u); }
 __device__ __forceinline__ float bf2f(bf16_t v) { return __uint_as_float((unsigned)v << 16); }
+__device__ __forceinline__ float reduce16(float x);
 __device__ __forceinline__ float wave_sum(float v) {
-#pragma unroll
-    for (int o = 32; o; o >>= 1) v += __shfl_xor(v, o);
-    return v;
+    v = reduce16(v);
+    const int b = __float_as_int(v);
+    return (__int_as_float(__builtin_amdgcn_readlane(b, 0)) + __int_as_float(__builtin_amdgcn_readlane(b, 16))) +
+           (__int_as_float(__builtin_amdgcn_readlane(b, 32)) + __int_as_float(__builtin_amdgcn_readlane(b, 48)));
 }
 template <int CTRL> __device__ __forceinline__ float dppmov(float x) { return __int_as_float(__builtin_amdgcn_update_dpp(0, __float_as_int(x), CTRL, 0xF, 0xF, true)); }
 __device__ __forceinline__ float reduce16(float x) {
@@ -64,7 +68,7 @@
 __device__ __forceinline__ float sigmoidf_(float x) { return 1.f / (1.f + __expf(-x)); }
 
 __device__ void rmsnorm_phase(const float* x, int nrows, const float* g1, bf16_t* o1, const float* g2, bf16_t* o2, float* of) {
-    const int tid_ = opaque_tid(), lane = tid_ & 63, gw = blockIdx.x * 4 + (tid_ >> 6), nw = gridDim.x * 4;
+    const int tid_ = opaque_tid(), lane = tid_ & 63, gw = blockIdx.x * NWV + (tid_ >> 6), nw = gridDim.x * NWV;
     for (int row = gw; row < nrows; row += nw) {
         const float4* xr = (const float4*)(x + (size_t)row * 1024);
         float4 v[4]; float ss = 0.f;
@@ -100,8 +104,8 @@
         int col0 = j.swiglu ? ((g & 1) * 2816 + 32 * (g >> 1)) : 32 * g;
         const bool colok = (col0 + 32 <= j.ncols);
 #pragma unroll
-        for (int i = 0; i < 8; ++i) {
-            const int kr = (tid >> 5) + 8 * i, c = tid & 31, k = k0 + kr;
+        for (int i = 0; i < 4; ++i) {
+            const int kr = (tid >> 5) + 16 * i, c = tid & 31, k = k0 + kr;
             float v = 0.f;
             if (colok && k < j.kvalid) {
                 v = j.src[(size_t)k * j.ld + col0 + c];
@@ -110,7 +114,7 @@
             lds[c * 72 + kr] = f2bf(v);
         }
         __syncthreads();
-        { const int c = tid >> 3, kc = (tid & 7) * 8;
+        if (tid < 256) { const int c = tid >> 3, kc = (tid & 7) * 8;
           const uint4 w = *(const uint4*)(lds + c * 72 + kc);
           *(uint4*)(j.dst + (size_t)(g * 32 + c) * j.dstK + k0 + kc) = w; }
         __syncthreads();
@@ -166,13 +170,16 @@
     if (E == E_SWIGLU) {
         bf16_t* o = (bf16_t*)e.o0; const int col = (n0 >> 1) + wn * 32 + l31;
 #pragma unroll
-        for (int mi = 0; mi < MI; ++mi)
+        for (int mi = 0; mi < MI; ++mi) {
+            int rb_ = m0 + wm * (MI * 32) + mi * 32 + 4 * half;
+            asm volatile("" : "+v"(rb_));
 #pragma unroll
             for (int i = 0; i < 16; ++i) {
-                const int row = m0 + wm * (MI * 32) + mi * 32 + 8 * (i >> 2) + 4 * half + (i & 3);
+                const int row = rb_ + 8 * (i >> 2) + (i & 3);
                 const float g = acc[mi][0][i], u = acc[mi][1][i];
                 o[(size_t)row * 2816 + col] = f2bf(g * sigmoidf_(g) * u);
             }
+        }
         return;
     }
 #pragma unroll
@@ -180,7 +187,8 @@
 #pragma unroll
         for (int ni = 0; ni < 2; ++ni) {
             const int col = n0 + wn * 64 + ni * 32 + l31;
-            const int rbase = m0 + wm * (MI * 32) + mi * 32 + 4 * half;
+            int rbase = m0 + wm * (MI * 32) + mi * 32 + 4 * half;
+            asm volatile("" : "+v"(rbase));
             if (E == E_KV || E == E_MEMKV) {
                 const bool isv = (E == E_KV) ? ((col & 127) >= 64) : (col >= 256);
                 if (isv) {
@@ -225,160 +233,94 @@
         }
 }
 
-#define EPI_DISPATCH(MI_) switch (gj.kind) { \
-        case E_BF16: epilogue<E_BF16, MI_>(acc, m0, n0, wm, wn, lane, e); break; \
-        case E_F32: epilogue<E_F32, MI_>(acc, m0, n0, wm, wn, lane, e); break; \
-        case E_RESID: epilogue<E_RESID, MI_>(acc, m0, n0, wm, wn, lane, e); break; \
-        case E_SWIGLU: epilogue<E_SWIGLU, MI_>(acc, m0, n0, wm, wn, lane, e); break; \
-        case E_DECAY: epilogue<E_DECAY, MI_>(acc, m0, n0, wm, wn, lane, e); break; \
-        case E_SIGB: epilogue<E_SIGB, MI_>(acc, m0, n0, wm, wn, lane, e); break; \
-        case E_KV: epilogue<E_KV, MI_>(acc, m0, n0, wm, wn, lane, e); break; \
-        case E_MEMKV: epilogue<E_MEMKV, MI_>(acc, m0, n0, wm, wn, lane, e); break; \
-        default: epilogue<E_MULG, MI_>(acc, m0, n0, wm, wn, lane, e); break; }
-
 __device__ void gemm_job(const GemmJob& gj, int& rot, char* smem) {
-    const bf16_t* A = gj.A; const bf16_t* W = gj.W; const int lda = gj.lda, K = gj.K, M = gj.M, N = gj.N; const Epi& e = gj.e;
 #ifdef NO_GEMM
     return;
 #endif
-
-    const int tid = opaque_tid(), lane = tid & 63, wave = tid >> 6, wm = wave >> 1, wn = wave & 1;
-    const int ntn = N >> 7, ntiles = (M >> 7) * ntn, KT = K >> 6, G = gridDim.x;
+    const bf16_t* A = gj.A; const bf16_t* W = gj.W; const int lda = gj.lda, K = gj.K, M = gj.M, N = gj.N; const Epi& e = gj.e;
+    const int tid = opaque_tid(), lane = tid & 63, wave = tid >> 6, wm = wave >> 2, wn = wave & 3;
+    const int ntn = (N + 255) >> 8, ntm = M >> 8, KT = K >> 6, G = gridDim.x;
     bf16_t* sA = (bf16_t*)smem;
-    bf16_t* sB = sA + 2 * 128 * 72;
+    bf16_t* sB = sA + 2 * 256 * 72;
     const int half = lane >> 5, l31 = lane & 31;
-    const int bp = (blockIdx.x + G - rot) % G, xcd = bp & 7, li = bp >> 3, GL = G >> 3;
-    const int mpx = (M >> 7) >> 3, mgsz = mpx < 8 ? mpx : 8, tpx = mpx * ntn, gsz = mgsz * ntn;
-    for (int idx = li; idx < tpx; idx += GL) {
-        const int grp = idx / gsz, rem = idx - grp * gsz, tn = rem / mgsz, tm = xcd * mpx + grp * mgsz + (rem - tn * mgsz), m0 = tm << 7, n0 = tn << 7;
-        f32x16 acc[2][2];
-#pragma unroll
-        for (int a = 0; a < 2; ++a)
+    const int bp = (blockIdx.x + G - rot) % G;
+    const bool xmap = (ntm & 7) == 0;
+    const int xcd = bp & 7, li = bp >> 3, GL = G >> 3, mpx = ntm >> 3, mgsz = mpx < 8 ? (mpx > 0 ? mpx : 1) : 8, gsz = mgsz * ntn;
+    const int tcount = xmap ? mpx * ntn : ntm * ntn, tstart = xmap ? li : bp, tstep = xmap ? GL : G;
+    for (int idx = tstart; idx < tcount; idx += tstep) {
+        int tm, tn;
+        if (xmap) { const int grp = idx / gsz, rem = idx - grp * gsz; tn = rem / mgsz; tm = xcd * mpx + grp * mgsz + (rem - tn * mgsz); }
+        else { tm = idx / ntn; tn = idx - tm * ntn; }
+        const int m0 = tm << 8, n0 = tn << 8;
+        const bool wact = (n0 + wn * 64) < N;
+        f32x16 acc[4][2];
+#pragma unroll
+        for (int a = 0; a < 4; ++a)
 #pragma unroll
             for (int b = 0; b < 2; ++b)
 #pragma unroll
                 for (int i = 0; i < 16; ++i) acc[a][b][i] = 0.f;
         u32x4 ra[4], rb[4];
-        const bf16_t* Ag = A + (size_t)(m0 + (tid >> 3)) * lda + (tid & 7) * 8;
-        const bf16_t* Wg = W + (size_t)(n0 + (tid >> 3)) * K + (tid & 7) * 8;
-#pragma unroll
-        for (int i = 0; i < 4; ++i) { ra[i] = *(const u32x4*)(Ag + (size_t)(32 * i) * lda); rb[i] = *(const u32x4*)(Wg + (size_t)(32 * i) * K); }
+        const char* Ab = (const char*)(A + (size_t)m0 * lda);
+        const char* Wb = (const char*)(W + (size_t)n0 * K);
+        const unsigned aoff = (unsigned)(((tid >> 3) * lda + (tid & 7) * 8) * 2), woff = (unsigned)(((tid >> 3) * K + (tid & 7) * 8) * 2);
+#define GLOAD_TILE(KT_) { _Pragma("unroll") for (int i = 0; i < 4; ++i) { \
+            ra[i] = *(const u32x4*)(Ab + ((size_t)(64 * i) * lda + (size_t)(KT_) * 64) * 2 + aoff); \
+            rb[i] = *(const u32x4*)(Wb + ((size_t)(64 * i) * K + (size_t)(KT_) * 64) * 2 + woff); } }
+        GLOAD_TILE(0)
         const int lofs = (tid >> 3) * 72 + (tid & 7) * 8;
 #pragma unroll
-        for (int i = 0; i < 4; ++i) { *(u32x4*)(sA + lofs + 32 * i * 72) = ra[i]; *(u32x4*)(sB + lofs + 32 * i * 72) = rb[i]; }
-        if (KT > 1) {
-#pragma unroll
-            for (int i = 0; i < 4; ++i) { ra[i] = *(const u32x4*)(Ag + (size_t)(32 * i) * lda + 64); rb[i] = *(const u32x4*)(Wg + (size_t)(32 * i) * K + 64); }
-        }
+        for (int i = 0; i < 4; ++i) { *(u32x4*)(sA + lofs + 64 * i * 72) = ra[i]; *(u32x4*)(sB + lofs + 64 * i * 72) = rb[i]; }
+        if (KT > 1) GLOAD_TILE(1)
         __syncthreads();
         for (int kt = 0; kt < KT; ++kt) {
             const int buf = kt & 1;
             if (kt + 1 < KT) {
-                bf16_t* da = sA + (buf ^ 1) * 128 * 72 + lofs; bf16_t* db = sB + (buf ^ 1) * 128 * 72 + lofs;
-#pragma unroll
-                for (int i = 0; i < 4; ++i) { *(u32x4*)(da + 32 * i * 72) = ra[i]; *(u32x4*)(db + 32 * i * 72) = rb[i]; }
-            }
-            if (kt + 2 < KT) {
-#pragma unroll
-                for (int i = 0; i < 4; ++i) { ra[i] = *(const u32x4*)(Ag + (size_t)(32 * i) * lda + (kt + 2) * 64); rb[i] = *(const u32x4*)(Wg + (size_t)(32 * i) * K + (kt + 2) * 64); }
-            }
-            const bf16_t* a_ = sA + buf * 128 * 72 + (wm * 64 + l31) * 72 + half * 8;
-            const bf16_t* b_ = sB + buf * 128 * 72 + (wn * 64 + l31) * 72 + half * 8;
+                bf16_t* da = sA + (buf ^ 1) * 256 * 72 + lofs; bf16_t* db = sB + (buf ^ 1) * 256 * 72 + lofs;
+#pragma unroll
+                for (int i = 0; i < 4; ++i) { *(u32x4*)(da + 64 * i * 72) = ra[i]; *(u32x4*)(db + 64 * i * 72) = rb[i]; }
+            }
+            if (kt + 2 < KT) GLOAD_TILE(kt + 2)
+            if (wact) {
+                const bf16_t* a_ = sA + buf * 256 * 72 + (wm * 128 + l31) * 72 + half * 8;
+                const bf16_t* b_ = sB + buf * 256 * 72 + (wn * 64 + l31) * 72 + half * 8;
 #define LDF(P_, O_) (*(const bf16x8*)((P_) + (O_)))
-#define MFMA4(A0, A1, B0, B1) acc[0][0] = __builtin_amdgcn_mfma_f32_32x32x16_bf16(A0, B0, acc[0][0], 0, 0, 0); acc[0][1] = __builtin_amdgcn_mfma_f32_32x32x16_bf16(A0, B1, acc[0][1], 0, 0, 0); \
-            acc[1][0] = __builtin_amdgcn_mfma_f32_32x32x16_bf16(A1, B0, acc[1][0], 0, 0, 0); acc[1][1] = __builtin_amdgcn_mfma_f32_32x32x16_bf16(A1, B1, acc[1][1], 0, 0, 0);
-            __builtin_amdgcn_sched_barrier(0);
-            bf16x8 fa0 = LDF(a_, 0), fb0 = LDF(b_, 0), fb1 = LDF(b_, 32 * 72), fa1 = LDF(a_, 32 * 72);
-            bf16x8 ga0 = LDF(a_, 16), gb0 = LDF(b_, 16), gb1 = LDF(b_, 32 * 72 + 16), ga1 = LDF(a_, 32 * 72 + 16);
-            __builtin_amdgcn_sched_barrier(0);
-            MFMA4(fa0, fa1, fb0, fb1)
-            fa0 = LDF(a_, 32); fb0 = LDF(b_, 32); fb1 = LDF(b_, 32 * 72 + 32); fa1 = LDF(a_, 32 * 72 + 32);
-            __builtin_amdgcn_sched_barrier(0);
-            MFMA4(ga0, ga1, gb0, gb1)
-            ga0 = LDF(a_, 48); gb0 = LDF(b_, 48); gb1 = LDF(b_, 32 * 72 + 48); ga1 = LDF(a_, 32 * 72 + 48);
-            __builtin_amdgcn_sched_barrier(0);
-            MFMA4(fa0, fa1, fb0, fb1)
-            MFMA4(ga0, ga1, gb0, gb1)
+#define MM(I_, J_, AF, BF) acc[I_][J_] = __builtin_amdgcn_mfma_f32_32x32x16_bf16(AF, BF, acc[I_][J_], 0, 0, 0);
+                bf16x8 b0 = LDF(b_, 0), b1 = LDF(b_, 32 * 72), a0 = LDF(a_, 0), a1 = LDF(a_, 32 * 72), a2, a3;
+#pragma unroll
+                for (int kk = 0; kk < 4; ++kk) {
+                    a2 = LDF(a_, 64 * 72 + kk * 16); a3 = LDF(a_, 96 * 72 + kk * 16);
+                    __builtin_amdgcn_sched_barrier(0);
+                    MM(0, 0, a0, b0) MM(0, 1, a0, b1) MM(1, 0, a1, b0) MM(1, 1, a1, b1)
+                    __builtin_amdgcn_sched_barrier(0);
+                    if (kk < 3) { a0 = LDF(a_, (kk + 1) * 16); a1 = LDF(a_, 32 * 72 + (kk + 1) * 16); }
+                    bf16x8 c0 = b0, c1 = b1;
+                    if (kk < 3) { b0 = LDF(b_, (kk + 1) * 16); b1 = LDF(b_, 32 * 72 + (kk + 1) * 16); }
+                    __builtin_amdgcn_sched_barrier(0);
+                    MM(2, 0, a2, c0) MM(2, 1, a2, c1) MM(3, 0, a3, c0) MM(3, 1, a3, c1)
+                    __builtin_amdgcn_sched_barrier(0);
+                }
 #undef LDF
-#undef MFMA4
+#undef MM
+            }
             __syncthreads();
         }
-        EPI_DISPATCH(2)
-    }
-    rot = (rot + 8 * (tpx % GL)) % G;
-}
-
-__device__ void gemm_job256(const GemmJob& gj, int& rot, char* smem) {
-#ifdef NO_GEMM
-    return;
-#endif
-    const bf16_t* A = gj.A; const bf16_t* W = gj.W; const int lda = gj.lda, K = gj.K, M = gj.M, N = gj.N; const Epi& e = gj.e;
-    const int tid = opaque_tid(), lane = tid & 63, wave = tid >> 6, wm = wave >> 1, wn = wave & 1;
-    const int ntn = N >> 7, ntiles = (M >> 8) * ntn, KT = K >> 5, G = gridDim.x;
-    bf16_t* sA = (bf16_t*)smem;
-    bf16_t* sB = sA + 2 * 256 * 40;
-    const int half = lane >> 5, l31 = lane & 31;
-    for (int t = (blockIdx.x + G - rot) % G; t < ntiles; t += G) {
-        const int tm = t / ntn, tn = t - tm * ntn, m0 = tm << 8, n0 = tn << 7;
-        f32x16 acc[4][2];
-#pragma unroll
-        for (int a = 0; a < 4; ++a)
-#pragma unroll
-            for (int b = 0; b < 2; ++b)
-#pragma unroll
-                for (int i = 0; i < 16; ++i) acc[a][b][i] = 0.f;
-        u32x4 ra[4], rb[2];
-        const bf16_t* Ag = A + (size_t)(m0 + (tid >> 2)) * lda + (tid & 3) * 8;
-        const bf16_t* Wg = W + (size_t)(n0 + (tid >> 2)) * K + (tid & 3) * 8;
-#pragma unroll
-        for (int i = 0; i < 4; ++i) ra[i] = *(const u32x4*)(Ag + (size_t)(64 * i) * lda);
-#pragma unroll
-        for (int i = 0; i < 2; ++i) rb[i] = *(const u32x4*)(Wg + (size_t)(64 * i) * K);
-        const int lofs = (tid >> 2) * 40 + (tid & 3) * 8;
-#pragma unroll
-        for (int i = 0; i < 4; ++i) *(u32x4*)(sA + lofs + 64 * i * 40) = ra[i];
-#pragma unroll
-        for (int i = 0; i < 2; ++i) *(u32x4*)(sB + lofs + 64 * i * 40) = rb[i];
-        __syncthreads();
-        for (int kt = 0; kt < KT; ++kt) {
-            const int buf = kt & 1;
-            if (kt + 1 < KT) {
-#pragma unroll
-                for (int i = 0; i < 4; ++i) ra[i] = *(const u32x4*)(Ag + (size_t)(64 * i) * lda + (kt + 1) * 32);
-#pragma unroll
-                for (int i = 0; i < 2; ++i) rb[i] = *(const u32x4*)(Wg + (size_t)(64 * i) * K + (kt + 1) * 32);
-            }
-            const bf16_t* a_ = sA + buf * 256 * 40 + (wm * 128 + l31) * 40 + half * 8;
-            const bf16_t* b_ = sB + buf * 128 * 40 + (wn * 64 + l31) * 40 + half * 8;
-#pragma unroll
-            for (int kk = 0; kk < 2; ++kk) {
-                bf16x8 af[4], bfr[2];
-#pragma unroll
-                for (int mi = 0; mi < 4; ++mi) af[mi] = *(const bf16x8*)(a_ + mi * 32 * 40 + kk * 16);
-#pragma unroll
-                for (int ni = 0; ni < 2; ++ni) bfr[ni] = *(const bf16x8*)(b_ + ni * 32 * 40 + kk * 16);
-#pragma unroll
-                for (int mi = 0; mi < 4; ++mi)
-#pragma unroll
-                    for (int ni = 0; ni < 2; ++ni) acc[mi][ni] = __builtin_amdgcn_mfma_f32_32x32x16_bf16(af[mi], bfr[ni], acc[mi][ni], 0, 0, 0);
-            }
-            if (kt + 1 < KT) {
-                bf16_t* da = sA + (buf ^ 1) * 256 * 40 + lofs; bf16_t* db = sB + (buf ^ 1) * 128 * 40 + lofs;
-#pragma unroll
-                for (int i = 0; i < 4; ++i) *(u32x4*)(da + 64 * i * 40) = ra[i];
-#pragma unroll
-                for (int i = 0; i < 2; ++i) *(u32x4*)(db + 64 * i * 40) = rb[i];
-            }
-            __syncthreads();
-        }
-        switch (gj.kind) {
-        case E_BF16: epilogue<E_BF16, 4>(acc, m0, n0, wm, wn, lane, e); break;
-        case E_RESID: epilogue<E_RESID, 4>(acc, m0, n0, wm, wn, lane, e); break;
-        case E_SWIGLU: epilogue<E_SWIGLU, 4>(acc, m0, n0, wm, wn, lane, e); break;
-        default: epilogue<E_KV, 4>(acc, m0, n0, wm, wn, lane, e); break;
-        }
-    }
-    rot = (rot + ntiles) % G;
+#undef GLOAD_TILE
+        if (wact) {
+            switch (gj.kind) {
+            case E_BF16: epilogue<E_BF16, 4>(acc, m0, n0, wm, wn, lane, e); break;
+            case E_F32: epilogue<E_F32, 4>(acc, m0, n0, wm, wn, lane, e); break;
+            case E_RESID: epilogue<E_RESID, 4>(acc, m0, n0, wm, wn, lane, e); break;
+            case E_SWIGLU: epilogue<E_SWIGLU, 4>(acc, m0, n0, wm, wn, lane, e); break;
+            case E_DECAY: epilogue<E_DECAY, 4>(acc, m0, n0, wm, wn, lane, e); break;
+            case E_SIGB: epilogue<E_SIGB, 4>(acc, m0, n0, wm, wn, lane, e); break;
+            case E_KV: epilogue<E_KV, 4>(acc, m0, n0, wm, wn, lane, e); break;
+            case E_MEMKV: epilogue<E_MEMKV, 4>(acc, m0, n0, wm, wn, lane, e); break;
+            default: epilogue<E_MULG, 4>(acc, m0, n0, wm, wn, lane, e); break;
+            }
+        }
+    }
+    rot = (rot + (xmap ? 8 * (tcount % GL) : tcount) ) % G;
 }
 
 template <int DQK, bool CAUSAL>
@@ -388,15 +330,16 @@
     return;
 #endif
 
-    constexpr int KS = DQK + 8, NKK = DQK / 16, KCH = DQK / 8, NKL = (64 * KCH) / 256;
+    constexpr int KS = DQK + 8, NKK = DQK / 16, KCH = DQK / 8, NCH = 64 * KCH, NKL = (NCH + NT - 1) / NT;
     const int tid = opaque_tid(), lane = tid & 63, wave = tid >> 6, half = lane >> 5, l31 = lane & 31;
+    const int xaddr = (lane ^ 32) << 2;
     bf16_t* sK = (bf16_t*)smem;
     bf16_t* sV = sK + 2 * 64 * KS;
-    const int nbh = 4 * nheads, upx = (nbh >> 3) * 64;
+    const int nbh = 4 * nheads, upx = (nbh >> 3) * 32;
     const int bp = (vb + G - rot) % G, xcd = bp & 7, li = bp >> 3, GL = G >> 3;
     for (int idx = li; idx < upx; idx += GL) {
-        const int hr = idx >> 6, qi = idx & 63, qb = (hr & 1) ? 63 - qi : qi, bh = xcd + 8 * hr, b = bh / nheads, h = bh - b * nheads;
-        const int q0 = qb * 128 + wave * 32, q = q0 + l31;
+        const int hr = idx >> 5, qi = idx & 31, qb = (hr & 1) ? 31 - qi : qi, bh = xcd + 8 * hr, b = bh / nheads, h = bh - b * nheads;
+        const int q0 = qb * 256 + wave * 32, q = q0 + l31;
         const size_t tokq = (size_t)b * S + q;
         bf16x8 qf[NKK];
         { const bf16_t* qp = Q + tokq * ldq + qcol0 + h * DQK + half * 8;
@@ -412,7 +355,7 @@
 #undef ROT2
             qf[NKK - 2] = __builtin_bit_cast(bf16x8, qa); qf[NKK - 1] = __builtin_bit_cast(bf16x8, qb_);
         }
-        const int ntiles = CAUSAL ? (qb * 2 + 2) : (nkeys >> 6);
+        const int ntiles = CAUSAL ? (qb * 4 + 4) : (nkeys >> 6);
         f32x16 o[2];
 #pragma unroll
         for (int a = 0; a < 2; ++a)
@@ -421,23 +364,20 @@
         float m = -1e30f, l = 0.f;
         const bf16_t* Kg = Kb + (size_t)bh * k_bh_stride;
         const bf16_t* Vg = VT + (size_t)bh * vt_bh_stride + (size_t)(tid >> 3) * vt_ld + (tid & 7) * 8;
-        u32x4 rk[NKL], rv[2];
-#pragma unroll
-        for (int i = 0; i < NKL; ++i) rk[i] = *(const u32x4*)(Kg + (size_t)(tid + 256 * i) * 8);
-#pragma unroll
-        for (int i = 0; i < 2; ++i) rv[i] = *(const u32x4*)(Vg + (size_t)(32 * i) * vt_ld);
-#pragma unroll
-        for (int i = 0; i < NKL; ++i) { const int c = tid + 256 * i; *(u32x4*)(sK + (c / KCH) * KS + (c % KCH) * 8) = rk[i]; }
-#pragma unroll
-        for (int i = 0; i < 2; ++i) *(u32x4*)(sV + ((tid >> 3) + 32 * i) * 72 + (tid & 7) * 8) = rv[i];
+        u32x4 rk[NKL], rv[1];
+#pragma unroll
+        for (int i = 0; i < NKL; ++i) { const int c = tid + NT * i; if (c < NCH) rk[i] = *(const u32x4*)(Kg + (size_t)c * 8); }
+        rv[0] = *(const u32x4*)(Vg);
+#pragma unroll
+        for (int i = 0; i < NKL; ++i) { const int c = tid + NT * i; if (c < NCH) *(u32x4*)(sK + (c / KCH) * KS + (c % KCH) * 8) = rk[i]; }
+        *(u32x4*)(sV + (tid >> 3) * 72 + (tid & 7) * 8) = rv[0];
         __syncthreads();
         for (int kt = 0; kt < ntiles; ++kt) {
             const int buf = kt & 1;
             if (kt + 1 < ntiles) {
 #pragma unroll
-                for (int i = 0; i < NKL; ++i) rk[i] = *(const u32x4*)(Kg + (size_t)(kt + 1) * 64 * DQK + (size_t)(tid + 256 * i) * 8);
-#pragma unroll
-                for (int i = 0; i < 2; ++i) rv[i] = *(const u32x4*)(Vg + (size_t)(32 * i) * vt_ld + (kt + 1) * 64);
+                for (int i = 0; i < NKL; ++i) { const int c = tid + NT * i; if (c < NCH) rk[i] = *(const u32x4*)(Kg + (size_t)(kt + 1) * 64 * DQK + (size_t)c * 8); }
+                rv[0] = *(const u32x4*)(Vg + (kt + 1) * 64);
             }
             if (!CAUSAL || kt * 64 <= q0 + 31) {
                 const bf16_t* kb_ = sK + buf * 64 * KS + l31 * KS + half * 8;
@@ -478,7 +418,7 @@
                 for (int kb = 0; kb < 2; ++kb)
 #pragma unroll
                     for (int i = 0; i < 16; ++i) mx = fmaxf(mx, s[kb][i]);
-                mx = fmaxf(mx, __shfl_xor(mx, 32));
+                mx = fmaxf(mx, __int_as_float(__builtin_amdgcn_ds_bpermute(xaddr, __float_as_int(mx))));
                 const float mn = fmaxf(m, mx), alpha = exp2f((m - mn) * scl), mc = mn * scl;
                 m = mn;
                 float ls = 0.f;
@@ -509,13 +449,12 @@
             if (kt + 1 < ntiles) {
                 bf16_t* dk = sK + (buf ^ 1) * 64 * KS; bf16_t* dv = sV + (buf ^ 1) * 64 * 72;
 #pragma unroll
-                for (int i = 0; i < NKL; ++i) { const int c = tid + 256 * i; *(u32x4*)(dk + (c / KCH) * KS + (c % KCH) * 8) = rk[i]; }
-#pragma unroll
-                for (int i = 0; i < 2; ++i) *(u32x4*)(dv + ((tid >> 3) + 32 * i) * 72 + (tid & 7) * 8) = rv[i];
+                for (int i = 0; i < NKL; ++i) { const int c = tid + NT * i; if (c < NCH) *(u32x4*)(dk + (c / KCH) * KS + (c % KCH) * 8) = rk[i]; }
+                *(u32x4*)(dv + (tid >> 3) * 72 + (tid & 7) * 8) = rv[0];
             }
             __syncthreads();
         }
-        l += __shfl_xor(l, 32);
+        l += __int_as_float(__builtin_amdgcn_ds_bpermute(xaddr, __float_as_int(l)));
         const float inv = 1.f / l;
         bf16_t* op = O + tokq * ldo + ocol0 + h * 64 + 4 * half;
 #pragma unroll
@@ -536,7 +475,7 @@
 
     const bf16_t* P = (const bf16_t*)(p.ws + WS_P); bf16_t* LIN = (bf16_t*)(p.ws + WS_LIN);
     const float* mu = p.in[6] + (size_t)layer * 2560 + 2304;
-    const int tid_ = opaque_tid(), lane = tid_ & 63, gw = blockIdx.x * 4 + (tid_ >> 6), nw = gridDim.x * 4;
+    const int tid_ = opaque_tid(), lane = tid_ & 63, gw = blockIdx.x * NWV + (tid_ >> 6), nw = gridDim.x * NWV;
     const float4 m4 = *(const float4*)(mu + lane * 4);
     for (int tok = gw; tok < T; tok += nw) {
         const int s = tok & (S - 1);
@@ -575,8 +514,8 @@
         const int mt = u / 12, h = u - mt * 12, m0 = mt * 128, hc = h * 64 + cg4;
         const float4 mur = *(const float4*)(mu + hc), muk = *(const float4*)(mu + 768 + hc), muv = *(const float4*)(mu + 1536 + hc);
         const float4 kkw4 = *(const float4*)(kkw + hc), kaw4 = *(const float4*)(kaw + hc), rkw4 = *(const float4*)(rkw + hc);
-        for (int it = 7; it >= 0; --it) {
-            const int tok = m0 + it * 16 + tokl, s = tok & (S - 1);
+        for (int it = 3; it >= 0; --it) {
+            const int tok = m0 + it * 32 + tokl, s = tok & (S - 1);
             bf16_t* pr = P + (size_t)tok * LDP + hc;
             const uint2 cr = *(const uint2*)pr, ck = *(const uint2*)(pr + 768), cv = *(const uint2*)(pr + 1536);
             uint2 qr, qk, qv; qr.x = qr.y = qk.x = qk.y = qv.x = qv.y = 0;
@@ -625,50 +564,58 @@
 #ifdef NO_SCAN
     return;
 #endif
-
     const bf16_t* P = (const bf16_t*)(p.ws + WS_P);
     const _Float16* E = (const _Float16*)(p.ws + WS_Z);
     const bf16_t* Bv = (const bf16_t*)(p.ws + WS_Z + ZSZ);
     const bf16_t* KK = (const bf16_t*)(p.ws + WS_Z + 2 * ZSZ);
     bf16_t* Y = (bf16_t*)(p.ws + WS_H);
-    float* sW = (float*)smem; float* sK = sW + 2048; float* sA = sK + 2048; float* sB = sA + 2048; float* sR = sB + 2048; float* sV = sR + 2048; float* sY = sV + 512; float* sYp = sY + 512;
-    const int tid = opaque_tid(), lane = tid & 63, wave = tid >> 6, row = wave * 4 + (lane >> 4), kg = lane & 15;
-    const int st_l = tid >> 3, c8 = (tid & 7) * 8;
+    constexpr int BUFF = 11264;
+    float* sBase = (float*)smem; float* sYp = sBase + 2 * BUFF;
+    const int tid = opaque_tid(), lane = tid & 63, wave = tid >> 6;
+    const bool comp = wave < 4;
+    const int row = (wave & 3) * 4 + (lane >> 4), kg = lane & 15;
+    const int stid = tid & 255, st_l = stid >> 3, c8 = (stid & 7) * 8;
     for (int u = blockIdx.x; u < 192; u += gridDim.x) {
         const int b = u / 48, h = (u % 48) >> 2, qt = u & 3;
         const size_t tok0 = (size_t)b * S;
         f32x2 S01 = {0.f, 0.f}, S23 = {0.f, 0.f};
-        struct SR { u32x4 r, k, a, b, v; h8 e; };
-        SR RA, RB; RA.v = (u32x4){0u, 0u, 0u, 0u}; RB.v = RA.v;
-        auto gload = [&](SR& R_, int ch) {
-            u32x4& gr = R_.r; u32x4& gk = R_.k; u32x4& ga = R_.a; u32x4& gb = R_.b; u32x4& gv = R_.v; h8& ge = R_.e;
+        u32x4 gr, gk, ga, gb, gv = {0u, 0u, 0u, 0u}; h8 ge;
+        auto gload = [&](int ch) {
             const size_t tok = tok0 + ch * 32 + st_l;
             gr = *(const u32x4*)(P + tok * LDP + h * 64 + c8);
             gk = *(const u32x4*)(P + tok * LDP + 768 + h * 64 + c8);
             ga = *(const u32x4*)(KK + tok * 768 + h * 64 + c8);
             gb = *(const u32x4*)(Bv + tok * 768 + h * 64 + c8);
             ge = *(const h8*)(E + tok * 768 + h * 64 + c8);
-            if (tid < 64) { const size_t tk = tok0 + ch * 32 + (tid >> 1); gv = *(const u32x4*)(P + tk * LDP + 1536 + h * 64 + qt * 16 + (tid & 1) * 8); }
+            if (stid < 64) { const size_t tk = tok0 + ch * 32 + (stid >> 1); gv = *(const u32x4*)(P + tk * LDP + 1536 + h * 64 + qt * 16 + (stid & 1) * 8); }
         };
         auto st4 = [&](float* dst, const u32x4& g) {
             f32x4 a, c; a[0] = bflo(g[0]); a[1] = bfhi(g[0]); a[2] = bflo(g[1]); a[3] = bfhi(g[1]); c[0] = bflo(g[2]); c[1] = bfhi(g[2]); c[2] = bflo(g[3]); c[3] = bfhi(g[3]);
             *(f32x4*)dst = a; *(f32x4*)(dst + 4) = c;
         };
-        gload(RA, 0); gload(RB, 1);
-        auto body = [&](SR& R_, int ch) {
-            u32x4& gr = R_.r; u32x4& gk = R_.k; u32x4& ga = R_.a; u32x4& gb = R_.b; u32x4& gv = R_.v; h8& ge = R_.e;
-            {
-                const int o = st_l * 64 + c8;
-                st4(sR + o, gr); st4(sK + o, gk); st4(sA + o, ga); st4(sB + o, gb);
-                float4 a, c; a.x = __expf(-(float)ge[0]); a.y = __expf(-(float)ge[1]); a.z = __expf(-(float)ge[2]); a.w = __expf(-(float)ge[3]);
-                c.x = __expf(-(float)ge[4]); c.y = __expf(-(float)ge[5]); c.z = __expf(-(float)ge[6]); c.w = __expf(-(float)ge[7]);
-                *(float4*)(sW + o) = a; *(float4*)(sW + o + 4) = c;
-                if (tid < 64) st4(sV + (tid >> 1) * 16 + (tid & 1) * 8, gv);
-            }
-            __syncthreads();
-            if (ch + 2 < 256) gload(R_, ch + 2);
-            {
-                unsigned a_cur = (unsigned)(size_t)(LAS char*)(sW + kg * 4), v_cur = (unsigned)(size_t)(LAS char*)(sV + row);
+        auto stage = [&](float* buf) {
+            const int o = st_l * 64 + c8;
+            st4(buf + 8192 + o, gr); st4(buf + 2048 + o, gk); st4(buf + 4096 + o, ga); st4(buf + 6144 + o, gb);
+            f32x4 a, c; a[0] = __expf(-(float)ge[0]); a[1] = __expf(-(float)ge[1]); a[2] = __expf(-(float)ge[2]); a[3] = __expf(-(float)ge[3]);
+            c[0] = __expf(-(float)ge[4]); c[1] = __expf(-(float)ge[5]); c[2] = __expf(-(float)ge[6]); c[3] = __expf(-(float)ge[7]);
+            *(f32x4*)(buf + o) = a; *(f32x4*)(buf + o + 4) = c;
+            if (stid < 64) st4(buf + 10240 + (stid >> 1) * 16 + (stid & 1) * 8, gv);
+        };
+        auto flush = [&](const float* buf, int ch) {
+            if (stid < 64) {
+                const float* yp = buf + 10752 + (stid >> 1) * 16 + (stid & 1) * 8;
+                const f32x4 a = *(const f32x4*)yp, c = *(const f32x4*)(yp + 4);
+                u32x4 w; w[0] = pk2(a[0], a[1]); w[1] = pk2(a[2], a[3]); w[2] = pk2(c[0], c[1]); w[3] = pk2(c[2], c[3]);
+                *(u32x4*)(Y + (tok0 + ch * 32 + (stid >> 1)) * 1024 + h * 64 + qt * 16 + (stid & 1) * 8) = w;
+            }
+        };
+        if (!comp) { gload(0); stage(sBase); gload(1); }
+        __syncthreads();
+        for (int ch = 0; ch < 256; ++ch) {
+            float* bufc = sBase + (ch & 1) * BUFF; float* bufo = sBase + ((ch & 1) ^ 1) * BUFF;
+            if (comp) {
+                float* sY = bufc + 10752;
+                unsigned a_cur = (unsigned)(size_t)(LAS char*)(bufc + kg * 4), v_cur = (unsigned)(size_t)(LAS char*)(bufc + 10240 + row);
                 f32x4 w0, k0, a0, b0, r0, w1, k1, a1, b1, r1, w2, k2, a2, b2, r2, w3, k3, a3, b3, r3; float v0, v1, v2, v3;
 #define SCAN_LOAD(W, K, A, B, R, V, AD, VD) asm volatile("ds_read_b128 %0, %6\n\tds_read_b128 %1, %6 offset:8192\n\tds_read_b128 %2, %6 offset:16384\n\tds_read_b128 %3, %6 offset:24576\n\tds_read_b128 %4, %6 offset:32768\n\tds_read_b32 %5, %7" \
                     : "=&v"(W), "=&v"(K), "=&v"(A), "=&v"(B), "=&v"(R), "=&v"(V) : "v"(AD), "v"(VD) : "memory")
@@ -707,7 +654,7 @@
                     SCAN_STEP(w3, k3, a3, b3, r3, v3, yv)
                     ypw[(sb + 3) * 256] = yv;
                     if ((q & 3) == 3) {
-                        const int hh = q >> 2, stp = lane >> 2, rw_ = wave * 4 + (lane & 3);
+                        const int hh = q >> 2, stp = lane >> 2, rw_ = (wave & 3) * 4 + (lane & 3);
                         const f32x4* pp = (const f32x4*)(sYp + stp * 256 + rw_ * 16);
                         const f32x4 q0 = pp[0], q1 = pp[1], q2 = pp[2], q3 = pp[3];
                         const float ysum = ((q0[0] + q0[1]) + (q0[2] + q0[3])) + ((q1[0] + q1[1]) + (q1[2] + q1[3])) + ((q2[0] + q2[1]) + (q2[2] + q2[3])) + ((q3[0] + q3[1]) + (q3[2] + q3[3]));
@@ -720,17 +667,13 @@
 #undef SCAN_LOAD
 #undef SCAN_WAIT
 #undef SCAN_STEP
+            } else {
+                if (ch > 0) flush(bufo, ch - 1);
+                if (ch + 1 < 256) { stage(bufo); if (ch + 2 < 256) gload(ch + 2); }
             }
             __syncthreads();
-            if (tid < 64) {
-                const float* yp = sY + (tid >> 1) * 16 + (tid & 1) * 8;
-                const float4 a = *(const float4*)yp, c = *(const float4*)(yp + 4);
-                uint4 w; w.x = pk2(a.x, a.y); w.y = pk2(a.z, a.w); w.z = pk2(c.x, c.y); w.w = pk2(c.z, c.w);
-                *(uint4*)(Y + (tok0 + ch * 32 + (tid >> 1)) * 1024 + h * 64 + qt * 16 + (tid & 1) * 8) = w;
-            }
-        };
-#pragma unroll 1
-        for (int ch = 0; ch < 256; ch += 2) { body(RA, ch); body(RB, ch + 1); }
+        }
+        if (!comp) flush(sBase + BUFF, 255);
         __syncthreads();
     }
 }
@@ -744,7 +687,7 @@
     const float* lg = p.in[15] + (size_t)layer * 768; const float* lb = p.in[16] + (size_t)layer * 768;
     const int tid = opaque_tid(), cg4 = (tid & 15) * 4;
     const int npairs = T * 12;
-    for (int pr = blockIdx.x * 16 + (tid >> 4); pr < npairs; pr += gridDim.x * 16) {
+    for (int pr = blockIdx.x * (NT / 16) + (tid >> 4); pr < npairs; pr += gridDim.x * (NT / 16)) {
         const int tok = pr / 12, h = pr - tok * 12, hc = h * 64 + cg4;
         bf16_t* yp = H + (size_t)tok * 1024 + hc;
         const uint2 y2 = *(const uint2*)yp, v2 = *(const uint2*)(P + (size_t)tok * LDP + 1536 + hc);
@@ -774,7 +717,7 @@
     const float* CKR = (const float*)(p.ws + WS_CKR); bf16_t* CKV = (bf16_t*)(p.ws + WS_CKV); bf16_t* KF = (bf16_t*)(p.ws + WS_KFULL);
     const float* rope = (const float*)(p.ws + WS_ROPE);
     const float* gq = p.in[32] + (size_t)j * 512; const float* gl = p.in[28];
-    const int tid_ = opaque_tid(), lane = tid_ & 63, gw = blockIdx.x * 4 + (tid_ >> 6), nw = gridDim.x * 4;
+    const int tid_ = opaque_tid(), lane = tid_ & 63, gw = blockIdx.x * NWV + (tid_ >> 6), nw = gridDim.x * NWV;
     for (int tok = gw; tok < T; tok += nw) {
         {
             const uint4 c = *(const uint4*)(PB + (size_t)tok * 768 + lane * 8);
@@ -813,7 +756,8 @@
 
 __device__ void rope_phase(const Params& p) {
     const int* pos = (const int*)p.in[2]; float* rope = (float*)(p.ws + WS_ROPE);
-    for (int idx = blockIdx.x * 256 + threadIdx.x; idx < T * 16; idx += gridDim.x * 256) {
+    const int tid_ = opaque_tid();
+    for (int idx = blockIdx.x * NT + tid_; idx < T * 16; idx += gridDim.x * NT) {
         const int tok = idx >> 4, i = idx & 15;
         const float invf = powf(10000.f, -(float)i / 16.f);
         const float ang = (float)pos[tok] * invf;
@@ -884,15 +828,14 @@
         else if ((rw || mla) && r == 0) { kind = 1; CL = L; }
         else if (rw && r == 9) { kind = 0; CL = L + 1; }
         else if (mla && r == 6 && L == 2) { kind = 0; CL = 3; }
-        const int GG = gridDim.x; const bool split = rw && r == 5 && GG >= 256;
-        if (rw && r == 0) kind = -1;
-        if (rw && r == 5) { kind = 1; CL = L; }
+        const int GG = gridDim.x; const bool split = false;
+
         if (split && GG == 512) { const int b_ = blockIdx.x; cvb = (b_ >= 192 && b_ < 256) ? b_ - 192 : (b_ >= 448 ? b_ - 384 : -1); cVG = 128; }
         else { cvb = split ? (int)blockIdx.x - 192 : (int)blockIdx.x; cVG = split ? GG - 192 : GG; }
         if (kind >= 0 && cvb >= 0) { ConvJob c; for (int idx = 0; get_conv_job(p, kind, CL, idx, c); ++idx) run_conv(c, rot, smem, cvb, cVG); }
     }
     { GemmJob g; for (int jn = 0; jn < 3; ++jn) if (get_gemm_job(p, ph, jn, g)) { gemm_job(g, rot, smem); } }
-    if (((rw && r == 5) || (mla && r == 3)) && cvb >= 0) {
+    if ((rw || mla) && r == 3) {
         const bf16_t* Q = rw ? (const bf16_t*)(ws + WS_P) : (const bf16_t*)(ws + WS_PROJB);
         attn_phase<64, false>(Q, rw ? LDP : 768, rw ? 2560 : 512, (const bf16_t*)(ws + WS_KMEM), 256 * 64, (const bf16_t*)(ws + WS_VTMEM), 64 * 256, 256, 4, 256, nullptr, MEMSCL, H, 1024, 768, rot, smem, cvb, cVG);
     }
@@ -966,10 +909,10 @@
     __syncthreads();
 }
 
-__global__ void __launch_bounds__(256, 2) yoco_mega(Params p) {
+__global__ void __launch_bounds__(NT) yoco_mega(Params p) {
     extern __shared__ __attribute__((aligned(16))) char smem[];
     cg::grid_group grid = cg::this_grid();
-    volatile LAS unsigned* st = (volatile LAS unsigned*)((LAS char*)smem + 73728);
+    volatile LAS unsigned* st = (volatile LAS unsigned*)((LAS char*)smem + LDS_MAIN);
     if (threadIdx.x == 0) { st[0] = 0u; st[1] = 0u; }
     __syncthreads();
     const XcdBarrier xb = xcd_barrier_post((unsigned*)(p.ws + WS_BAR), st);
@@ -1009,9 +952,9 @@
         hipGetDevice(&dev);
         hipDeviceGetAttribute(&cus, hipDeviceAttributeMultiprocessorCount, dev);
         hipFuncSetAttribute((const void*)yoco_mega, hipFuncAttributeMaxDynamicSharedMemorySize, LDS_BYTES);
-        hipOccupancyMaxActiveBlocksPerMultiprocessor(&per_cu, (const void*)yoco_mega, 256, LDS_BYTES);
+        hipOccupancyMaxActiveBlocksPerMultiprocessor(&per_cu, (const void*)yoco_mega, NT, LDS_BYTES);
         if (per_cu < 1) per_cu = 1;
-        if (per_cu > 2) per_cu = 2;
+        if (per_cu > 1) per_cu = 1;
         grid_blocks = cus * per_cu;
         if (ws_size < WS_END) fprintf(stderr, "kernel_launch: workspace too small: %zu < %zu\n", ws_size, (size_t)WS_END);
         if (n_in != 40) fprintf(stderr, "kernel_launch: expected 40 inputs, got %d\n", n_in);
@@ -1022,13 +965,13 @@
 #if MULTI_LAUNCH
     for (int ph = 0; ph < 44; ++ph) {
         p.ph_lo = ph; p.ph_hi = ph + 1;
-        hipLaunchKernelGGL(yoco_mega, dim3(grid_blocks), dim3(256), LDS_BYTES, stream, p);
+        hipLaunchKernelGGL(yoco_mega, dim3(grid_blocks), dim3(NT), LDS_BYTES, stream, p);
     }
 #else
     p.ph_lo = 0; p.ph_hi = 44;
     (void)hipMemsetAsync((char*)d_ws + WS_BAR, 0, 16384, stream);
     void* args[] = {&p};
-    hipError_t e = hipLaunchCooperativeKernel((const void*)yoco_mega, dim3(grid_blocks), dim3(256), args, LDS_BYTES, stream);
+    hipError_t e = hipLaunchCooperativeKernel((const void*)yoco_mega, dim3(grid_blocks), dim3(NT), args, LDS_BYTES, stream);
     if (e != hipSuccess) fprintf(stderr, "cooperative launch failed: %s (grid %d)\n", hipGetErrorString(e), grid_blocks);
 #endif
 }
```

Measured after the change: 10.12 ms. 4.4% less time.
